# Optimization experiments

Measured on AMD Instinct MI355X. Metric: run time of the kernel, lower is better.

Reference implementation:

```python
"""One inference step (two trunk layers) of a hybrid recurrent decoder whose every layer is a single
mixer sub-layer made of four parallel head groups: S5 | HGRN2 | GLA | RetNet, each widened with a SiLU gate path.
The prompt group and the sample group share the same weights.

Inputs:
  x_prompt (BATCH, SEQ, D_MODEL), x_sample (DEC_BATCH, DEC_SEQ, D_MODEL)
  state_s5_re, state_s5_im : (DEPTH, DEC_BATCH, S5_GROUPS, S5_STATE)   complex S5 state (real / imag)
  state_hgrn               : (DEPTH, DEC_BATCH, HG_HEADS, HG_DK, HG_DV)
  state_gla                : (DEPTH, DEC_BATCH, GLA_HEADS, GLA_DK, GLA_DV)
  state_ret                : (DEPTH, DEC_BATCH, RET_HEADS, RET_DK, RET_DV)
  weights stacked over DEPTH (see setup_inputs).
Output tuple:
  (y_prompt (BATCH, SEQ, D_MODEL), y_sample (DEC_BATCH, DEC_SEQ, D_MODEL),
   new_s5_re_p, new_s5_im_p, new_hgrn_p, new_gla_p, new_ret_p      -- leading dims (DEPTH, BATCH),
   new_s5_re_s, new_s5_im_s, new_hgrn_s, new_gla_s, new_ret_s      -- leading dims (DEPTH, DEC_BATCH))
"""
import math
import jax
import jax.numpy as jnp
from jax import lax
import numpy as np

D_MODEL = 1024
BATCH = 8
SEQ = 2048
DEPTH = 2
DEC_BATCH = 128
DEC_SEQ = 1
PAST_LEN = 16384

MIX_WIDTH = D_MODEL
BRANCH = MIX_WIDTH // 4
S5_CH = 16
S5_GROUPS = BRANCH // S5_CH
S5_STATE = 64
HG_HEADS = 4
HG_DK = BRANCH // HG_HEADS
HG_DV = BRANCH // HG_HEADS
GLA_HEADS = 4
GLA_DK = BRANCH // (2 * GLA_HEADS)
GLA_DV = BRANCH // GLA_HEADS
GLA_LOWRANK = 16
GLA_TAU = 16.0
RET_HEADS = 4
RET_DK = BRANCH // (2 * RET_HEADS)
RET_DV = BRANCH // RET_HEADS
GATED_CHUNK = 16
RET_CHUNK = 64
ROPE_BASE = 10000.0
EPS = 1e-6
SPLIT_WIDTHS = (BRANCH, BRANCH,
                BRANCH, BRANCH, BRANCH, BRANCH,
                GLA_HEADS * GLA_DK, GLA_HEADS * GLA_DK, BRANCH, GLA_LOWRANK, BRANCH,
                RET_HEADS * RET_DK, RET_HEADS * RET_DK, BRANCH, BRANCH)
N_IN = sum(SPLIT_WIDTHS)


def rmsnorm(x, w):
    xf = x.astype(jnp.float32)
    y = xf * lax.rsqrt(jnp.mean(xf * xf, axis=-1, keepdims=True) + EPS)
    return (y * w.astype(jnp.float32)).astype(x.dtype)


def split_heads(t, n_heads):
    b, l, w = t.shape
    return t.reshape(b, l, n_heads, w // n_heads).transpose(0, 2, 1, 3)


def merge_heads(t):
    b, h, l, d = t.shape
    return t.transpose(0, 2, 1, 3).reshape(b, l, h * d)


def head_rmsnorm(o, g):
    h, d = o.shape[1], o.shape[3]
    y = o * lax.rsqrt(jnp.mean(o * o, axis=-1, keepdims=True) + EPS)
    return y * g.astype(jnp.float32).reshape(h, 1, d)


def head_layernorm(o, g):
    h, d = o.shape[1], o.shape[3]
    c = o - jnp.mean(o, axis=-1, keepdims=True)
    y = c * lax.rsqrt(jnp.mean(c * c, axis=-1, keepdims=True) + EPS)
    return y * g.astype(jnp.float32).reshape(h, 1, d)


def rotary(t, pos):
    half = t.shape[-1] // 2
    inv = ROPE_BASE ** (-jnp.arange(half, dtype=jnp.float32) / half)
    ang = pos.astype(jnp.float32)[:, None] * inv[None, :]
    cos, sin = jnp.cos(ang), jnp.sin(ang)
    t1, t2 = t[..., :half], t[..., half:]
    return jnp.concatenate([t1 * cos - t2 * sin, t1 * sin + t2 * cos], axis=-1)


def s5_branch(u, s0_re, s0_im, lam_re, lam_im, log_step, b_re, b_im, c_re, c_im, d_skip, w_glu):
    bn, l, _ = u.shape
    uf = u.reshape(bn, l, S5_GROUPS, S5_CH)
    lr = lam_re.astype(jnp.float32)
    li = lam_im.astype(jnp.float32)
    step = jnp.exp(log_step.astype(jnp.float32))[:, None]
    mag = jnp.exp(lr * step)
    ab_re = mag * jnp.cos(li * step)
    ab_im = mag * jnp.sin(li * step)
    den = lr * lr + li * li
    nr = ab_re - 1.0
    f_re = (nr * lr + ab_im * li) / den
    f_im = (ab_im * lr - nr * li) / den
    br = b_re.astype(jnp.float32)
    bi = b_im.astype(jnp.float32)
    bb_re = f_re[..., None] * br - f_im[..., None] * bi
    bb_im = f_re[..., None] * bi + f_im[..., None] * br
    bu_re = jnp.einsum('blgc,gpc->blgp', uf, bb_re)
    bu_im = jnp.einsum('blgc,gpc->blgp', uf, bb_im)
    a_re = jnp.broadcast_to(ab_re, bu_re.shape)
    a_im = jnp.broadcast_to(ab_im, bu_im.shape)

    def combine(e1, e2):
        a1r, a1i, b1r, b1i = e1
        a2r, a2i, b2r, b2i = e2
        return (a2r * a1r - a2i * a1i, a2r * a1i + a2i * a1r,
                a2r * b1r - a2i * b1i + b2r, a2r * b1i + a2i * b1r + b2i)

    _, _, s_re, s_im = lax.associative_scan(combine, (a_re, a_im, bu_re, bu_im), axis=1)
    t1 = jnp.arange(1, l + 1, dtype=jnp.float32)[:, None, None]
    pm = jnp.exp(lr * step * t1)
    pa = li * step * t1
    p_re = pm * jnp.cos(pa)
    p_im = pm * jnp.sin(pa)
    s0r = s0_re[:, None]
    s0i = s0_im[:, None]
    s_re = s_re + p_re * s0r - p_im * s0i
    s_im = s_im + p_re * s0i + p_im * s0r
    y = (jnp.einsum('blgp,gcp->blgc', s_re, c_re.astype(jnp.float32))
         - jnp.einsum('blgp,gcp->blgc', s_im, c_im.astype(jnp.float32))
         + uf * d_skip.astype(jnp.float32).reshape(S5_GROUPS, S5_CH))
    y = jax.nn.gelu(y.reshape(bn, l, BRANCH))
    y = y * jax.nn.sigmoid(jnp.einsum('blc,cn->bln', y, w_glu.astype(jnp.float32)))
    return y, s_re[:, -1], s_im[:, -1]


def gated_chunk_scan(q, k, v, g, s0):
    bn, h, l, dk = q.shape
    dv = v.shape[-1]
    c = math.gcd(l, GATED_CHUNK)
    n = l // c
    causal = jnp.tril(jnp.ones((c, c), dtype=bool))[:, :, None]

    def to_chunks(t):
        return jnp.moveaxis(t.reshape(bn, h, n, c, t.shape[-1]), 2, 0)

    def step(S, inp):
        qc, kc, vc, gc = inp
        b = jnp.cumsum(gc, axis=2)
        diff = b[:, :, :, None, :] - b[:, :, None, :, :]
        w = jnp.where(causal, jnp.exp(jnp.where(causal, diff, 0.0)), 0.0)
        att = jnp.einsum('bhtk,bhsk,bhtsk->bhts', qc, kc, w)
        o = (jnp.einsum('bhtk,bhkv->bhtv', qc * jnp.exp(b), S)
             + jnp.einsum('bhts,bhsv->bhtv', att, vc))
        b_last = b[:, :, -1:, :]
        S = (S * jnp.exp(b_last)[:, :, 0, :, None]
             + jnp.einsum('bhsk,bhsv->bhkv', kc * jnp.exp(b_last - b), vc))
        return S, o

    S, o = lax.scan(step, s0, (to_chunks(q), to_chunks(k), to_chunks(v), to_chunks(g)))
    return jnp.moveaxis(o, 0, 2).reshape(bn, h, l, dv), S


def retention_chunk_scan(q, k, v, s0):
    bn, h, l, dk = q.shape
    dv = v.shape[-1]
    c = math.gcd(l, RET_CHUNK)
    n = l // c
    log_gamma = jnp.log1p(-jnp.exp2(-5.0 - jnp.arange(h, dtype=jnp.float32)))
    idx = jnp.arange(c, dtype=jnp.float32)
    rel = idx[:, None] - idx[None, :]
    causal = rel >= 0
    decay = jnp.where(causal, jnp.exp(jnp.where(causal, rel, 0.0)[None] * log_gamma[:, None, None]), 0.0)
    inner = jnp.exp((idx[None, :] + 1.0) * log_gamma[:, None])
    kdec = jnp.exp((c - 1.0 - idx[None, :]) * log_gamma[:, None])
    cdec = jnp.exp(c * log_gamma)

    def to_chunks(t):
        return jnp.moveaxis(t.reshape(bn, h, n, c, t.shape[-1]), 2, 0)

    def step(S, inp):
        qc, kc, vc = inp
        o_inter = jnp.einsum('bhtk,bhkv->bhtv', qc, S) * inner[None, :, :, None]
        scores = jnp.einsum('bhtk,bhsk->bhts', qc, kc) * decay[None]
        o = o_inter + jnp.einsum('bhts,bhsv->bhtv', scores, vc)
        S = (S * cdec[None, :, None, None]
             + jnp.einsum('bhsk,bhsv->bhkv', kc * kdec[None, :, :, None], vc))
        return S, o

    S, o = lax.scan(step, s0, (to_chunks(q), to_chunks(k), to_chunks(v)))
    return jnp.moveaxis(o, 0, 2).reshape(bn, h, l, dv), S


def mixer_layer(x, pos, s5_re0, s5_im0, hg0, gla0, ret0, lb, p):
    f32 = jnp.float32
    h = rmsnorm(x, p['norm_w'])
    proj = jnp.einsum('bld,dn->bln', h, p['w_in']).astype(f32)
    offs = [int(o) for o in np.cumsum(SPLIT_WIDTHS)[:-1]]
    (s5_u, s5_z, hg_q, hg_f, hg_i, hg_z, gla_q, gla_k, gla_v, gla_lr, gla_z,
     ret_q, ret_k, ret_v, ret_z) = jnp.split(proj, offs, axis=-1)

    y_s5, s5_re, s5_im = s5_branch(s5_u, s5_re0.astype(f32), s5_im0.astype(f32), p['s5_lam_re'], p['s5_lam_im'],
                                   p['s5_log_step'], p['s5_b_re'], p['s5_b_im'], p['s5_c_re'], p['s5_c_im'],
                                   p['s5_d'], p['s5_w_glu'])

    lbh = lb.reshape(HG_HEADS, 1, HG_DK)
    log_f = jnp.logaddexp(jnp.log(lbh), jnp.log1p(-lbh) + jax.nn.log_sigmoid(split_heads(hg_f, HG_HEADS)))
    o_hg, hg_new = gated_chunk_scan(split_heads(hg_q, HG_HEADS), -jnp.expm1(log_f),
                                    split_heads(hg_i, HG_HEADS), log_f, hg0.astype(f32))
    y_hg = merge_heads(head_rmsnorm(o_hg, p['hgrn_norm_w']))

    g_gla = jax.nn.log_sigmoid(jnp.einsum('blr,rn->bln', gla_lr, p['gla_w_gate_up'].astype(f32))
                               + p['gla_b_gate'].astype(f32)) / GLA_TAU
    o_gla, gla_new = gated_chunk_scan(split_heads(gla_q, GLA_HEADS) * GLA_DK ** -0.5,
                                      split_heads(gla_k, GLA_HEADS), split_heads(gla_v, GLA_HEADS),
                                      split_heads(g_gla, GLA_HEADS), gla0.astype(f32))
    y_gla = merge_heads(head_rmsnorm(o_gla, p['gla_norm_w']))

    rq = rotary(split_heads(ret_q, RET_HEADS), pos)
    rk = rotary(split_heads(ret_k, RET_HEADS), pos) * RET_DK ** -0.5
    o_ret, ret_new = retention_chunk_scan(rq, rk, split_heads(ret_v, RET_HEADS), ret0.astype(f32))
    y_ret = merge_heads(head_layernorm(o_ret, p['ret_norm_w']))

    mix = jnp.concatenate([y_s5 * jax.nn.silu(s5_z), y_hg * jax.nn.silu(hg_z),
                           y_gla * jax.nn.silu(gla_z), y_ret * jax.nn.silu(ret_z)], axis=-1)
    out = jnp.einsum('bln,nd->bld', mix, p['w_out'].astype(f32))
    return x + out.astype(x.dtype), (s5_re, s5_im, hg_new, gla_new, ret_new)


def setup_inputs(seed: int = 0) -> dict:
    key = jax.random.key(seed)
    ks = jax.random.split(key, 26)
    f32 = jnp.float32
    nrm = lambda k, s, sc: jax.random.normal(k, s, f32) * sc
    lam_re = -0.5 * jnp.exp(nrm(ks[14], (DEPTH, S5_GROUPS, S5_STATE), 0.05))
    lam_im = math.pi * jnp.arange(S5_STATE, dtype=f32)[None, None, :] + nrm(ks[15], (DEPTH, S5_GROUPS, S5_STATE), 0.05)
    log_step = math.log(1e-3) + jax.random.uniform(ks[16], (DEPTH, S5_GROUPS), f32) * (math.log(1e-1) - math.log(1e-3))
    return {
        'x_prompt': nrm(ks[0], (BATCH, SEQ, D_MODEL), 1.0),
        'x_sample': nrm(ks[1], (DEC_BATCH, DEC_SEQ, D_MODEL), 1.0),
        'state_s5_re': nrm(ks[2], (DEPTH, DEC_BATCH, S5_GROUPS, S5_STATE), 0.5),
        'state_s5_im': nrm(ks[3], (DEPTH, DEC_BATCH, S5_GROUPS, S5_STATE), 0.5),
        'state_hgrn': nrm(ks[4], (DEPTH, DEC_BATCH, HG_HEADS, HG_DK, HG_DV), 0.3),
        'state_gla': nrm(ks[5], (DEPTH, DEC_BATCH, GLA_HEADS, GLA_DK, GLA_DV), 0.3),
        'state_ret': nrm(ks[6], (DEPTH, DEC_BATCH, RET_HEADS, RET_DK, RET_DV), 0.3),
        'norm_w': 1.0 + nrm(ks[7], (DEPTH, D_MODEL), 0.02),
        'final_norm_w': 1.0 + nrm(ks[8], (D_MODEL,), 0.02),
        'w_in': nrm(ks[9], (DEPTH, D_MODEL, N_IN), D_MODEL ** -0.5),
        'w_out': nrm(ks[10], (DEPTH, MIX_WIDTH, D_MODEL), MIX_WIDTH ** -0.5),
        's5_lam_re': lam_re,
        's5_lam_im': lam_im,
        's5_log_step': log_step,
        's5_b_re': nrm(ks[11], (DEPTH, S5_GROUPS, S5_STATE, S5_CH), (2 * S5_CH) ** -0.5),
        's5_b_im': nrm(ks[12], (DEPTH, S5_GROUPS, S5_STATE, S5_CH), (2 * S5_CH) ** -0.5),
        's5_c_re': nrm(ks[13], (DEPTH, S5_GROUPS, S5_CH, S5_STATE), (2 * S5_STATE) ** -0.5),
        's5_c_im': nrm(ks[17], (DEPTH, S5_GROUPS, S5_CH, S5_STATE), (2 * S5_STATE) ** -0.5),
        's5_d': nrm(ks[18], (DEPTH, BRANCH), 1.0),
        's5_w_glu': nrm(ks[19], (DEPTH, BRANCH, BRANCH), BRANCH ** -0.5),
        'hgrn_lb_logits': nrm(ks[20], (DEPTH, HG_HEADS * HG_DK), 1.0),
        'hgrn_norm_w': 1.0 + nrm(ks[21], (DEPTH, BRANCH), 0.02),
        'gla_w_gate_up': nrm(ks[22], (DEPTH, GLA_LOWRANK, GLA_HEADS * GLA_DK), GLA_LOWRANK ** -0.5),
        'gla_b_gate': nrm(ks[23], (DEPTH, GLA_HEADS * GLA_DK), 0.1),
        'gla_norm_w': 1.0 + nrm(ks[24], (DEPTH, BRANCH), 0.02),
        'ret_norm_w': 1.0 + nrm(ks[25], (DEPTH, BRANCH), 0.02),
    }


def reference(x_prompt, x_sample, state_s5_re, state_s5_im, state_hgrn, state_gla, state_ret,
              norm_w, final_norm_w, w_in, w_out, s5_lam_re, s5_lam_im, s5_log_step,
              s5_b_re, s5_b_im, s5_c_re, s5_c_im, s5_d, s5_w_glu, hgrn_lb_logits, hgrn_norm_w,
              gla_w_gate_up, gla_b_gate, gla_norm_w, ret_norm_w):
    f32 = jnp.float32
    bp, lp = x_prompt.shape[0], x_prompt.shape[1]
    ls = x_sample.shape[1]
    pos_p = jnp.arange(lp)
    pos_s = PAST_LEN + jnp.arange(ls)
    lb_all = jnp.cumsum(jax.nn.softmax(hgrn_lb_logits.astype(f32), axis=0), axis=0)
    lb_all = lb_all - lb_all[0:1]

    xp, xs = x_prompt, x_sample
    new_p = ([], [], [], [], [])
    new_s = ([], [], [], [], [])
    for l in range(DEPTH):
        p = {
            'norm_w': norm_w[l], 'w_in': w_in[l], 'w_out': w_out[l],
            's5_lam_re': s5_lam_re[l], 's5_lam_im': s5_lam_im[l], 's5_log_step': s5_log_step[l],
            's5_b_re': s5_b_re[l], 's5_b_im': s5_b_im[l], 's5_c_re': s5_c_re[l], 's5_c_im': s5_c_im[l],
            's5_d': s5_d[l], 's5_w_glu': s5_w_glu[l], 'hgrn_norm_w': hgrn_norm_w[l],
            'gla_w_gate_up': gla_w_gate_up[l], 'gla_b_gate': gla_b_gate[l], 'gla_norm_w': gla_norm_w[l],
            'ret_norm_w': ret_norm_w[l],
        }
        xp, st_p = mixer_layer(xp, pos_p,
                               jnp.zeros((bp, S5_GROUPS, S5_STATE), f32), jnp.zeros((bp, S5_GROUPS, S5_STATE), f32),
                               jnp.zeros((bp, HG_HEADS, HG_DK, HG_DV), f32),
                               jnp.zeros((bp, GLA_HEADS, GLA_DK, GLA_DV), f32),
                               jnp.zeros((bp, RET_HEADS, RET_DK, RET_DV), f32),
                               lb_all[l], p)
        xs, st_s = mixer_layer(xs, pos_s, state_s5_re[l], state_s5_im[l], state_hgrn[l], state_gla[l],
                               state_ret[l], lb_all[l], p)
        for i in range(5):
            new_p[i].append(st_p[i])
            new_s[i].append(st_s[i])
    y_prompt = rmsnorm(xp, final_norm_w)
    y_sample = rmsnorm(xs, final_norm_w)
    return (y_prompt, y_sample,
            jnp.stack(new_p[0]), jnp.stack(new_p[1]), jnp.stack(new_p[2]), jnp.stack(new_p[3]), jnp.stack(new_p[4]),
            jnp.stack(new_s[0]), jnp.stack(new_s[1]), jnp.stack(new_s[2]), jnp.stack(new_s[3]), jnp.stack(new_s[4]))
```

## Files before the change

kernel.hip:

```cpp
#include <hip/hip_runtime.h>
#include <cstdio>
#include <cstdint>
namespace pg8 {
#define PG8_LAS __attribute__((address_space(3)))
typedef unsigned short bf16_t;
typedef short bf16x8 __attribute__((ext_vector_type(8)));
typedef float f32x4 __attribute__((ext_vector_type(4)));
typedef unsigned u32x4 __attribute__((ext_vector_type(4)));
constexpr int BM = 256, BK = 64, HALF = 128, HTB = HALF * BK * 2  , STAGE_BYTES = 8 * HTB, NXCD = 8, WGM = 8;

__host__ __device__ __forceinline__ int lds_byte(int r, int c) { const int st = (r >> 4) * 2 + (c >> 5), rr = r & 15, cc = c & 31, ob = rr * 64 + cc * 2; return st * 1024 + (ob ^ (((ob >> 9) & 1) << 5)); }
__host__ __device__ __forceinline__ void stage_rc(int b, int& R, int& C) { const int st = b / 1024, sb = b % 1024, swz = sb ^ (((sb >> 9) & 1) << 5); R = (st >> 1) * 16 + swz / 64; C = (st & 1) * 32 + (swz % 64) / 2; }
__host__ __device__ __forceinline__ int perm32(int rho) { const int n = rho >> 4, i = rho & 15; return 8 * (i >> 2) + 4 * n + (i & 3); }

struct Unit { int pm, pn; };
struct Gemm { const bf16_t* A; const bf16_t* Bt; int M, N, K; };

struct StaticOrder {
    int nM, nN, nwg, G, c;
    __host__ __device__ __forceinline__ void init(int M, int N, int G_, int c_) { nM = M / BM; nN = N / BM; nwg = nM * nN; G = G_; c = c_; }
    __host__ __device__ __forceinline__ bool next(int i, Unit& u) const {
        const long L = (long)i * G + c; if (L >= nwg) return false;
        int wgid = (int)L; { const int q = nwg / NXCD, r = nwg % NXCD, xcd = wgid % NXCD, off = wgid / NXCD; wgid = (xcd < r ? xcd * (q + 1) : r * (q + 1) + (xcd - r) * q) + off; }
        const int nig = WGM * nN, gid = wgid / nig, fm = gid * WGM, gsz = (nM - fm) < WGM ? (nM - fm) : WGM;
        u.pm = fm + ((wgid % nig) % gsz); u.pn = (wgid % nig) / gsz; return true;
    }
    __device__ __forceinline__ void a_ready(const Unit&) const {}
    __device__ __forceinline__ void done(const Unit&) const {}
};
__device__ __forceinline__ unsigned cvt_pk_bf16(float lo, float hi) { unsigned r; asm volatile("v_cvt_pk_bf16_f32 %0, %1, %2" : "=v"(r) : "v"(lo), "v"(hi)); return r; }
template <class Epi, class Sched, bool ALIGN_EPI = false, bool SP2 = false>
__device__ __forceinline__ void gemm_phase(PG8_LAS unsigned char* lds, const Gemm g, const Sched& S, const Epi& E) {
    int tid_ = threadIdx.x; asm volatile("" : "+v"(tid_)); const int tid = tid_, wid = __builtin_amdgcn_readfirstlane(tid >> 6), lane = tid & 63, wr = wid >> 2, wc = wid & 3, fr = lane & 15, fq = lane >> 4;
    const int K = g.K, nt = K / BK;
    unsigned voffA[2], voffB[2];
#pragma unroll
    for (int i = 0; i < 2; ++i) { int R, C; stage_rc(tid * 16 + i * 8192, R, C); const int Rb = Epi::PERM ? ((R & ~31) + perm32(R & 31)) : R;
        voffA[i] = (unsigned)(R * K + C) * 2u; voffB[i] = (unsigned)(Rb * K + C) * 2u; }
    const size_t kstep = (size_t)(BK * 2);
    const size_t hstep = (size_t)HALF * K * 2;
    const size_t tstep = 2 * hstep;
    const unsigned ldsw = (unsigned)wid * 1024u;
    const int aoff = lds_byte(wr * 64 + fr, fq * 8), boff = lds_byte(wc * 32 + fr, fq * 8);
#define PG8_SA(b, h) (((b) * 2 + (h)) * HTB)
#define PG8_SB(b, h) ((4 + (b) * 2 + (h)) * HTB)
#define PG8_STAGE(bufoff, gbase, voff) do { _Pragma("unroll") for (int _i = 0; _i < 2; ++_i) \
        __builtin_amdgcn_global_load_lds((const unsigned*)((const char*)(gbase) + (voff)[_i]), (PG8_LAS unsigned*)(lds + (bufoff) + ldsw + _i * 8192), 16, 0, 0); } while (0)
#define PG8_LDA(dst, b, h) do { _Pragma("unroll") for (int m = 0; m < 4; ++m) _Pragma("unroll") for (int k = 0; k < 2; ++k) dst[m][k] = *(const PG8_LAS bf16x8*)(lds + PG8_SA(b, h) + aoff + m * 2048 + k * 1024); } while (0)
#define PG8_LDB(dst, b, h) do { _Pragma("unroll") for (int n = 0; n < 2; ++n) _Pragma("unroll") for (int k = 0; k < 2; ++k) dst[n][k] = *(const PG8_LAS bf16x8*)(lds + PG8_SB(b, h) + boff + n * 2048 + k * 1024); } while (0)
#define PG8_MMA(ai, bj, At, Bt) do { __builtin_amdgcn_s_setprio(1); _Pragma("unroll") for (int m = 0; m < 4; ++m) _Pragma("unroll") for (int n = 0; n < 2; ++n) _Pragma("unroll") for (int k = 0; k < 2; ++k) \
        acc[ai][bj][m][n] = __builtin_amdgcn_mfma_f32_16x16x32_bf16(Bt[n][k], At[m][k], acc[ai][bj][m][n], 0, 0, 0); __builtin_amdgcn_s_setprio(0); } while (0)
#define PG8_WAIT_V(n) asm volatile("s_waitcnt vmcnt(" #n ")" ::: "memory")
#define PG8_WAIT_L(n) asm volatile("s_waitcnt lgkmcnt(" #n ")" ::: "memory")
#define PG8_BAR __builtin_amdgcn_s_barrier()
#define PG8_SCHED __builtin_amdgcn_sched_barrier(0)
    Unit cur, nxt; int ui = 0;
    if (!S.next(0, cur)) return;
    f32x4 acc[2][2][4][2];
#pragma unroll
    for (int a = 0; a < 2; ++a)
#pragma unroll
        for (int b = 0; b < 2; ++b)
#pragma unroll
            for (int m = 0; m < 4; ++m)
#pragma unroll
                for (int n = 0; n < 2; ++n) acc[a][b][m][n] = (f32x4){0.f, 0.f, 0.f, 0.f};
    bf16x8 At[4][2], B0[2][2], B1[2][2];
    const char* cA = (const char*)g.A + (size_t)cur.pm * tstep; const char* cB = (const char*)g.Bt + (size_t)cur.pn * tstep;
    S.a_ready(cur);
    if constexpr (SP2) {
        PG8_STAGE(PG8_SB(0, 0), cB, voffB); PG8_STAGE(PG8_SB(0, 1), cB + hstep, voffB); PG8_STAGE(PG8_SA(0, 0), cA, voffA); PG8_STAGE(PG8_SA(0, 1), cA + hstep, voffA);
        if (wr == 1) PG8_BAR;
        PG8_WAIT_V(2); PG8_BAR;
        PG8_STAGE(PG8_SB(1, 0), cB + kstep, voffB); PG8_STAGE(PG8_SA(1, 0), cA + kstep, voffA); PG8_STAGE(PG8_SB(1, 1), cB + hstep + kstep, voffB);
        PG8_WAIT_V(6); PG8_BAR;
    } else {
        PG8_STAGE(PG8_SB(0, 0), cB, voffB); PG8_STAGE(PG8_SA(0, 0), cA, voffA); PG8_STAGE(PG8_SB(0, 1), cB + hstep, voffB); PG8_STAGE(PG8_SA(0, 1), cA + hstep, voffA);
        if (wr == 1) PG8_BAR;
        PG8_WAIT_V(4); PG8_BAR;
        PG8_STAGE(PG8_SB(1, 0), cB + kstep, voffB); PG8_STAGE(PG8_SA(1, 0), cA + kstep, voffA); PG8_STAGE(PG8_SB(1, 1), cB + hstep + kstep, voffB);
        PG8_WAIT_V(6); PG8_BAR;
    }
    for (;;) {
        const bool has_next = S.next(ui + 1, nxt);
        const char* nA = has_next ? (const char*)g.A + (size_t)nxt.pm * tstep : cA; const char* nB = has_next ? (const char*)g.Bt + (size_t)nxt.pn * tstep : cB;
        for (int t = 0; t < nt; t += 2) {
            const bool last = (t == nt - 2);
            const char* a1 = cA + (size_t)(t + 1) * kstep;
            const char* a2 = last ? nA : cA + (size_t)(t + 2) * kstep; const char* b2 = last ? nB : cB + (size_t)(t + 2) * kstep;
            const char* a3 = a2 + kstep; const char* b3 = b2 + kstep;
            if (last && has_next) S.a_ready(nxt);
            if constexpr (SP2) {
            PG8_LDB(B0, 0, 0); PG8_LDB(B1, 0, 1); PG8_SCHED; PG8_LDA(At, 0, 0); PG8_STAGE(PG8_SA(1, 1), a1 + hstep, voffA);
            PG8_WAIT_V(8); PG8_WAIT_L(0); PG8_BAR; PG8_MMA(0, 0, At, B0); PG8_MMA(0, 1, At, B1); PG8_BAR; PG8_SCHED;
            PG8_LDA(At, 0, 1); PG8_STAGE(PG8_SB(0, 0), b2, voffB); PG8_STAGE(PG8_SB(0, 1), b2 + hstep, voffB); PG8_STAGE(PG8_SA(0, 0), a2, voffA);
            PG8_WAIT_V(8); PG8_WAIT_L(0); PG8_BAR; PG8_MMA(1, 0, At, B0); PG8_MMA(1, 1, At, B1); PG8_BAR; PG8_SCHED;
            PG8_LDB(B0, 1, 0); PG8_LDB(B1, 1, 1); PG8_SCHED; PG8_LDA(At, 1, 0); PG8_STAGE(PG8_SA(0, 1), a2 + hstep, voffA);
            PG8_WAIT_V(8); PG8_WAIT_L(0); PG8_BAR; PG8_MMA(0, 0, At, B0); PG8_MMA(0, 1, At, B1); PG8_BAR; PG8_SCHED;
            PG8_LDA(At, 1, 1); PG8_STAGE(PG8_SB(1, 0), b3, voffB); PG8_STAGE(PG8_SB(1, 1), b3 + hstep, voffB); PG8_STAGE(PG8_SA(1, 0), a3, voffA);
            PG8_WAIT_V(8); PG8_WAIT_L(0); PG8_BAR; PG8_MMA(1, 0, At, B0); PG8_MMA(1, 1, At, B1); PG8_BAR; PG8_SCHED;
            } else {
            PG8_LDB(B0, 0, 0); PG8_SCHED; PG8_LDA(At, 0, 0); PG8_STAGE(PG8_SA(1, 1), a1 + hstep, voffA);
            PG8_WAIT_L(8); PG8_BAR; PG8_WAIT_L(0); PG8_MMA(0, 0, At, B0); PG8_BAR; PG8_SCHED;
            PG8_LDB(B1, 0, 1); PG8_STAGE(PG8_SB(0, 0), b2, voffB);
            PG8_BAR; PG8_WAIT_L(0); PG8_MMA(0, 1, At, B1); PG8_BAR;
            PG8_LDA(At, 0, 1); PG8_STAGE(PG8_SA(0, 0), a2, voffA);
            PG8_BAR; PG8_WAIT_L(0); PG8_MMA(1, 0, At, B0); PG8_BAR; PG8_SCHED;
            PG8_STAGE(PG8_SB(0, 1), b2 + hstep, voffB);
            PG8_WAIT_V(6); PG8_BAR; PG8_MMA(1, 1, At, B1); PG8_BAR;
            PG8_LDB(B0, 1, 0); PG8_SCHED; PG8_LDA(At, 1, 0); PG8_STAGE(PG8_SA(0, 1), a2 + hstep, voffA);
            PG8_WAIT_L(8); PG8_BAR; PG8_WAIT_L(0); PG8_MMA(0, 0, At, B0); PG8_BAR; PG8_SCHED;
            PG8_LDB(B1, 1, 1); PG8_STAGE(PG8_SB(1, 0), b3, voffB);
            PG8_BAR; PG8_WAIT_L(0); PG8_MMA(0, 1, At, B1); PG8_BAR;
            PG8_LDA(At, 1, 1); PG8_STAGE(PG8_SA(1, 0), a3, voffA);
            PG8_BAR; PG8_WAIT_L(0); PG8_MMA(1, 0, At, B0); PG8_BAR; PG8_SCHED;
            PG8_STAGE(PG8_SB(1, 1), b3 + hstep, voffB);
            PG8_WAIT_V(6); PG8_BAR; PG8_MMA(1, 1, At, B1); PG8_BAR;
            }
        }
        if constexpr (ALIGN_EPI) { if (wr == 0) PG8_BAR; }
        if constexpr (!Epi::AFTER_DRAIN) { E(acc, cur, wr, wc, fr, fq); S.done(cur); }
        if (!has_next) break;
#pragma unroll
        for (int a = 0; a < 2; ++a)
#pragma unroll
            for (int b = 0; b < 2; ++b)
#pragma unroll
                for (int m = 0; m < 4; ++m)
#pragma unroll
                    for (int n = 0; n < 2; ++n) acc[a][b][m][n] = (f32x4){0.f, 0.f, 0.f, 0.f};
        cur = nxt; cA = nA; cB = nB; ++ui;
        if constexpr (ALIGN_EPI) { if (wr == 1) PG8_BAR; }
    }
    PG8_WAIT_V(0);
    if constexpr (!ALIGN_EPI) { if (wr == 0) PG8_BAR; }
    PG8_BAR;
    if constexpr (Epi::AFTER_DRAIN) { E.fused(acc, cur, wr, wc, fr, fq, lds, wid, lane); S.done(cur); }
#undef PG8_SA
#undef PG8_SB
#undef PG8_STAGE
#undef PG8_LDA
#undef PG8_LDB
#undef PG8_MMA
#undef PG8_WAIT_V
#undef PG8_WAIT_L
#undef PG8_BAR
#undef PG8_SCHED
}
}

#ifndef MK_N_LAUNCHES
#define MK_N_LAUNCHES 1
#endif
constexpr int N_PHASES = 12;
#ifndef DUP_MASK
#define DUP_MASK 0
#endif
#define NREP(k) ((((DUP_MASK) >> (k)) & 1) ? 2 : 1)
constexpr int N_LAUNCHES = MK_N_LAUNCHES;
constexpr int NWAVES = 8;
constexpr int DM = 1024, NBATCH = 8, SEQ = 2048, TP = NBATCH * SEQ, NS = 128, TT = TP + NS;
constexpr int NPROJ = 3072;
constexpr int NIN = 3088;
constexpr int CH = 64, NCH = SEQ / CH, NBC = NBATCH * NCH;
constexpr float EPS = 1e-6f;
constexpr int POS_S = 16384;
constexpr int C_S5U = 0, C_S5Z = 256, C_HGQ = 512, C_HGF = 768, C_HGI = 1024, C_HGZ = 1280, C_GLQ = 1536, C_GLK = 1664, C_GLV = 1792, C_GLZ = 2048, C_RTQ = 2304, C_RTK = 2432, C_RTV = 2560, C_RTZ = 2816;
enum { I_XP = 0, I_XS, I_S5RE, I_S5IM, I_SHG, I_SGLA, I_SRET, I_NORMW, I_FNORMW, I_WIN, I_WOUT, I_LAMRE, I_LAMIM, I_LOGSTEP, I_BRE, I_BIM, I_CRE, I_CIM, I_S5D, I_WGLU, I_LBLOG, I_HGNW, I_GLWUP, I_GLB, I_GLNW, I_RTNW, N_INPUTS };
constexpr size_t O_YP = 0, O_YS = O_YP + (size_t)TP * DM, O_S5RE_P = O_YS + (size_t)NS * DM, O_S5IM_P = O_S5RE_P + 2 * 8 * 1024, O_HG_P = O_S5IM_P + 2 * 8 * 1024,
    O_GLA_P = O_HG_P + 2 * 8 * 16384, O_RET_P = O_GLA_P + 2 * 8 * 8192, O_S5RE_S = O_RET_P + 2 * 8 * 8192, O_S5IM_S = O_S5RE_S + 2 * 128 * 1024, O_HG_S = O_S5IM_S + 2 * 128 * 1024,
    O_GLA_S = O_HG_S + (size_t)2 * 128 * 16384, O_RET_S = O_GLA_S + (size_t)2 * 128 * 8192, O_END = O_RET_S + (size_t)2 * 128 * 8192;

constexpr size_t MiB = 1u << 20;
constexpr size_t WS_CTL = 0, CTL_ZERO_BYTES = 64 * 1024;
constexpr size_t WS_WIN = 2 * MiB;
constexpr size_t WS_WOUT = 14 * MiB;
constexpr size_t WS_WLR = 18 * MiB;
constexpr size_t WS_WGLU = WS_WLR + 64 * 1024;
constexpr size_t WS_BBT = WS_WGLU + 256 * 1024;
constexpr size_t WS_CCN = WS_BBT + 128 * 1024;
constexpr size_t WS_S5A = WS_CCN + 128 * 1024;
constexpr size_t WS_LB = WS_S5A + 32 * 1024;
constexpr size_t WS_ROT = WS_LB + 4 * 1024;
constexpr size_t WS_XB = 20 * MiB;
constexpr size_t WS_ROWSS = 53 * MiB;
constexpr size_t WS_ROWSS_S = WS_ROWSS + (size_t)TP * 16 * 4;
constexpr size_t WS_LR = 55 * MiB;
constexpr size_t WS_PROJ = 57 * MiB;
constexpr size_t WS_MIX = 154 * MiB;
constexpr size_t WS_SLOC = 187 * MiB;
constexpr size_t WS_DEC = 219 * MiB;
constexpr size_t WS_S5LOC = 220 * MiB;
constexpr size_t WS_END = 224 * MiB;
static_assert(WS_ROT + 2 * 2048 * 16 * 4 + 256 <= WS_XB && WS_XB + (size_t)TT * DM * 2 <= WS_ROWSS && WS_ROWSS_S + 128 * 32 * 4 <= WS_LR && WS_LR + (size_t)TT * 16 * 4 <= WS_PROJ, "ws map");
static_assert(WS_PROJ + (size_t)TT * NPROJ * 2 <= WS_MIX && WS_MIX + (size_t)TT * DM * 2 <= WS_SLOC && WS_SLOC + (size_t)NBC * 32768 * 4 <= WS_DEC && WS_DEC + (size_t)NBC * 512 * 4 <= WS_S5LOC && WS_S5LOC + (size_t)NBC * 2048 * 4 <= WS_END, "ws map");
constexpr int CW_BAR = 4096;

constexpr int RING_BYTES = 131072;
constexpr int LDSCTL_OFF = RING_BYTES, MISC_OFF = LDSCTL_OFF + 320;
constexpr int LDS_BYTES = 147456;

#define LAS __attribute__((address_space(3)))
typedef unsigned short bf16;
typedef short bf16x8 __attribute__((ext_vector_type(8)));
typedef short bf16x4 __attribute__((ext_vector_type(4)));
typedef float f32x4 __attribute__((ext_vector_type(4)));
typedef float f32x2 __attribute__((ext_vector_type(2)));
typedef float f32x16 __attribute__((ext_vector_type(16)));
typedef unsigned u32x4 __attribute__((ext_vector_type(4)));
typedef unsigned u32x2 __attribute__((ext_vector_type(2)));
#define RLX_AGENT __ATOMIC_RELAXED, __HIP_MEMORY_SCOPE_AGENT
#define LDS_WAIT() asm volatile("s_waitcnt lgkmcnt(0)" ::: "memory")
#define VM_WAIT() asm volatile("s_waitcnt vmcnt(0)" ::: "memory")

__device__ __forceinline__ void bsync() { __builtin_amdgcn_fence(__ATOMIC_RELEASE, "workgroup"); __builtin_amdgcn_s_barrier(); __builtin_amdgcn_fence(__ATOMIC_ACQUIRE, "workgroup"); }
__device__ __forceinline__ unsigned f2bf(float f) { unsigned u = __builtin_bit_cast(unsigned, f); return (u + 0x7fffu + ((u >> 16) & 1u)) >> 16; }
__device__ __forceinline__ unsigned pk2(float lo, float hi) { return f2bf(lo) | (f2bf(hi) << 16); }
__device__ __forceinline__ float bf2f(short b) { return __builtin_bit_cast(float, ((unsigned)(unsigned short)b) << 16); }
__device__ __forceinline__ u32x4 pack8(const float* v) { u32x4 w; w.x = pk2(v[0], v[1]); w.y = pk2(v[2], v[3]); w.z = pk2(v[4], v[5]); w.w = pk2(v[6], v[7]); return w; }
__device__ __forceinline__ float sigmoidf_(float x) { return 1.0f / (1.0f + __expf(-x)); }
__device__ __forceinline__ float siluf_(float x) { return x / (1.0f + __expf(-x)); }
__device__ __forceinline__ float logsigmoidf_(float x) { return fminf(x, 0.f) - log1pf(__expf(-fabsf(x))); }
__device__ __forceinline__ float gelu_tanh(float x) { const float u = 0.7978845608028654f * (x + 0.044715f * x * x * x); return 0.5f * x * (1.0f + tanhf(u)); }
__device__ __forceinline__ float wave_sum(float v) {
#pragma unroll
    for (int o = 1; o < 64; o <<= 1) v += __shfl_xor(v, o);
    return v;
}

#define XB_TMO      128
#define XB_XCNT(j)  (256  + 64 * (j))
#define XB_XSUB(j)  (1280 + 64 * (j))
#define XB_XGEN(j)  (2304 + 64 * (j))
#define XB_TOP      3328
#define XB_TOPGEN   3392
#define XCD_BAR_WORDS 3456
#define XB_SPIN_CAP (1u << 18)
__device__ __forceinline__ unsigned xb_ld(unsigned* p)              { return __hip_atomic_load(p, __ATOMIC_RELAXED, __HIP_MEMORY_SCOPE_AGENT); }
__device__ __forceinline__ unsigned xb_add(unsigned* p, unsigned v) { return __hip_atomic_fetch_add(p, v, __ATOMIC_RELAXED, __HIP_MEMORY_SCOPE_AGENT); }
__device__ __forceinline__ unsigned xb_xcc_id() { return (unsigned)__builtin_amdgcn_s_getreg((3 << 11) | 20) & 0xFu; }
#define XB_SPIN(cond, bar) do { unsigned _sp = 0; while (cond) { __builtin_amdgcn_s_sleep(1); \
    if ((++_sp & 255u) == 0u) { if (xb_ld(&(bar)[XB_TMO])) break; if (_sp > XB_SPIN_CAP) { atomicAdd(&(bar)[XB_TMO], 1u); break; } } } } while (0)
struct XcdBarrier { unsigned* bar; unsigned x; volatile LAS unsigned* st; };
__device__ __forceinline__ XcdBarrier xcd_barrier_post(unsigned* bar, volatile LAS unsigned* st) {
    XcdBarrier b; b.bar = bar; b.x = xb_xcc_id(); b.st = st;
    if (threadIdx.x == 0) (void)xb_add(&bar[XB_XCNT(b.x)], 1u);
    return b;
}
__device__ __forceinline__ void xcd_barrier_complete(unsigned* bar, unsigned x, unsigned& nloc, unsigned& nx) {
    const unsigned G = gridDim.x * gridDim.y * gridDim.z;
    unsigned sum, cnt, mine, sp = 0u;
    for (;;) {
        sum = 0u; cnt = 0u; mine = 0u;
#pragma unroll
        for (unsigned j = 0; j < 16; ++j) { const unsigned c = xb_ld(&bar[XB_XCNT(j)]); sum += c; cnt += (c > 0u) ? 1u : 0u; mine = (j == x) ? c : mine; }
        if (sum == G) break;
        __builtin_amdgcn_s_sleep(1);
        if ((++sp & 255u) == 0u) { if (xb_ld(&bar[XB_TMO])) break; if (sp > XB_SPIN_CAP) { atomicAdd(&bar[XB_TMO], 1u); break; } }
    }
    nloc = mine > 0u ? mine : 1u; nx = cnt > 0u ? cnt : 1u;
}
__device__ __forceinline__ void xcd_barrier(const XcdBarrier& b) {
    asm volatile("s_waitcnt vmcnt(0)" ::: "memory");
    bsync();
    if (threadIdx.x == 0) {
        unsigned* bar = b.bar;
        __builtin_amdgcn_s_waitcnt(0);
        unsigned nloc = b.st[0], nx = b.st[1];
        if (nloc == 0u) { xcd_barrier_complete(bar, b.x, nloc, nx); b.st[0] = nloc; b.st[1] = nx; }
        const unsigned old = xb_add(&bar[XB_XSUB(b.x)], 1u);
        const unsigned gen = old / nloc;
        if (old + 1u == (gen + 1u) * nloc) {
            __builtin_amdgcn_fence(__ATOMIC_RELEASE, "agent");
            asm volatile("s_waitcnt vmcnt(0)" ::: "memory");
            const unsigned og = xb_add(&bar[XB_TOP], 1u);
            const unsigned tg = og / nx;
            if (og + 1u == (tg + 1u) * nx) xb_add(&bar[XB_TOPGEN], 1u);
            else XB_SPIN(xb_ld(&bar[XB_TOPGEN]) == tg, bar);
            __builtin_amdgcn_fence(__ATOMIC_ACQUIRE, "agent");
            xb_add(&bar[XB_XGEN(b.x)], 1u);
            asm volatile("s_waitcnt vmcnt(0)" ::: "memory");
        } else {
            XB_SPIN(xb_ld(&bar[XB_XGEN(b.x)]) == gen, bar);
            __builtin_amdgcn_fence(__ATOMIC_ACQUIRE, "agent");
            asm volatile("s_waitcnt vmcnt(0)" ::: "memory");
        }
    }
    bsync();
}

struct Args { const float* in[N_INPUTS]; float* out; unsigned char* ws; int ph_lo, ph_hi, li, pad; };
#define KARG (F.kp)
#define INP(i) ((const float*)KARG->in[i])
#define OUTP ((float*)KARG->out)
#define WSP ((unsigned char*)KARG->ws)
#define P_WIN ((bf16*)(WSP + WS_WIN))
#define P_WOUT ((bf16*)(WSP + WS_WOUT))
#define P_WLR ((bf16*)(WSP + WS_WLR))
#define P_WGLU ((bf16*)(WSP + WS_WGLU))
#define P_BBT ((bf16*)(WSP + WS_BBT))
#define P_CCN ((bf16*)(WSP + WS_CCN))
#define P_XB ((bf16*)(WSP + WS_XB))
#define P_PROJ ((bf16*)(WSP + WS_PROJ))
#define P_MIX ((bf16*)(WSP + WS_MIX))
#define P_S5A ((float*)(WSP + WS_S5A))
#define P_LB ((float*)(WSP + WS_LB))
#define P_ROT ((float*)(WSP + WS_ROT))
#define P_ROWSS ((float*)(WSP + WS_ROWSS))
#define P_ROWSS_S ((float*)(WSP + WS_ROWSS_S))
#define P_LR ((float*)(WSP + WS_LR))
#define P_SLOC ((float*)(WSP + WS_SLOC))
#define P_DEC ((float*)(WSP + WS_DEC))
#define P_S5LOC ((float*)(WSP + WS_S5LOC))
typedef const __attribute__((address_space(4))) Args* KargPtr;
struct Frame { LAS unsigned char* lds; int tid, lane, wave, G, bid; KargPtr kp; };
__device__ __forceinline__ Frame fresh(const Frame& F0) {
    Frame R; R.lds = F0.lds; int t = F0.tid; asm volatile("" : "+v"(t)); R.tid = t; R.lane = t & 63; R.wave = __builtin_amdgcn_readfirstlane(t >> 6);
    int g = F0.G, b = F0.bid; asm volatile("" : "+s"(g), "+s"(b)); R.G = g; R.bid = b;
    KargPtr p = F0.kp; asm volatile("" : "+s"(p)); R.kp = p; return R;
}

namespace pg8 {
struct EpiProj {
    static constexpr bool PERM = true, AFTER_DRAIN = false;
    bf16_t* O; const float* rowss;
    __device__ __forceinline__ void operator()(const f32x4 (&acc)[2][2][4][2], const Unit& u, int wr, int wc, int fr, int fq) const {
        const int row0 = u.pm * BM + wr * 64 + fr, col0 = u.pn * BM + wc * 32 + 8 * fq;
#pragma unroll
        for (int ai = 0; ai < 2; ++ai)
#pragma unroll
            for (int m = 0; m < 4; ++m) {
                const int row = row0 + ai * HALF + m * 16;
                const f32x4* rp = (const f32x4*)(rowss + (size_t)row * 16);
                const f32x4 p0 = rp[0], p1 = rp[1], p2 = rp[2], p3 = rp[3];
                const float ss = ((p0[0] + p0[1]) + (p0[2] + p0[3])) + ((p1[0] + p1[1]) + (p1[2] + p1[3])) + ((p2[0] + p2[1]) + (p2[2] + p2[3])) + ((p3[0] + p3[1]) + (p3[2] + p3[3]));
                const float rstd = 1.0f / sqrtf(ss * (1.0f / 1024.0f) + 1e-6f);
                bf16_t* rowp = O + (size_t)row * 3072 + col0;
#pragma unroll
                for (int bj = 0; bj < 2; ++bj) { const f32x4 v0 = acc[ai][bj][m][0] * rstd, v1 = acc[ai][bj][m][1] * rstd;
                    u32x4 w; w.x = cvt_pk_bf16(v0[0], v0[1]); w.y = cvt_pk_bf16(v0[2], v0[3]); w.z = cvt_pk_bf16(v1[0], v1[1]); w.w = cvt_pk_bf16(v1[2], v1[3]);
                    *(u32x4*)(rowp + bj * HALF) = w; }
            }
    }
};
struct EpiRes {
    static constexpr bool PERM = false, AFTER_DRAIN = false;
    const float* base; float* xo; bf16_t* xb; float* rowss;
    __device__ __forceinline__ void operator()(const f32x4 (&acc)[2][2][4][2], const Unit& u, int wr, int wc, int fr, int fq) const {
        const int row0 = u.pm * BM + wr * 64 + fr, col0 = u.pn * BM + wc * 32 + 4 * fq;
#pragma unroll
        for (int ai = 0; ai < 2; ++ai)
#pragma unroll
            for (int m = 0; m < 4; ++m) {
                const int row = row0 + ai * HALF + m * 16; const size_t off = (size_t)row * 1024 + col0; float ss = 0.f;
#pragma unroll
                for (int bj = 0; bj < 2; ++bj)
#pragma unroll
                    for (int n = 0; n < 2; ++n) { const f32x4 bs = *(const f32x4*)(base + off + bj * HALF + n * 16); const f32x4 o = bs + acc[ai][bj][m][n];
                        *(f32x4*)(xo + off + bj * HALF + n * 16) = o; ss += (o[0] * o[0] + o[1] * o[1]) + (o[2] * o[2] + o[3] * o[3]);
                        if (xb) { typedef unsigned u32x2v __attribute__((ext_vector_type(2))); u32x2v w; w.x = cvt_pk_bf16(o[0], o[1]); w.y = cvt_pk_bf16(o[2], o[3]); *(u32x2v*)(xb + off + bj * HALF + n * 16) = w; } }
                ss += __shfl_xor(ss, 16); ss += __shfl_xor(ss, 32);
                if (fq == 0) rowss[(size_t)row * 16 + u.pn * 4 + wc] = ss;
                asm volatile("" ::: "memory");
            }
    }
};
}

__device__ __forceinline__ f32x4 tile16(const LAS bf16* A, int lda, const LAS bf16* Bt, int ldb, int K, int lane) {
    const LAS bf16* ap = A + (lane & 15) * lda + 8 * (lane >> 4);
    const LAS bf16* bp = Bt + (lane & 15) * ldb + 8 * (lane >> 4);
    f32x4 acc = {0.f, 0.f, 0.f, 0.f};
    for (int k0 = 0; k0 < K; k0 += 32) {
        const bf16x8 a = *(const LAS bf16x8*)(ap + k0), b = *(const LAS bf16x8*)(bp + k0);
        acc = __builtin_amdgcn_mfma_f32_16x16x32_bf16(a, b, acc, 0, 0, 0);
    }
    return acc;
}

template <int NT>
__device__ __forceinline__ void small_unit(const bf16* A, const bf16* Bt, int wave, int lane, f32x4 (&acc)[NT]) {
    const bf16* ap = A + (size_t)(16 * wave + (lane & 15)) * 1024 + 8 * (lane >> 4);
    const bf16* bp = Bt + (size_t)(lane & 15) * 1024 + 8 * (lane >> 4);
#pragma unroll
    for (int n = 0; n < NT; ++n) acc[n] = (f32x4){0.f, 0.f, 0.f, 0.f};
#pragma unroll 4
    for (int ks = 0; ks < 32; ++ks) {
        const bf16x8 a = *(const bf16x8*)(ap + 32 * ks);
#pragma unroll
        for (int n = 0; n < NT; ++n) { const bf16x8 b = *(const bf16x8*)(bp + (size_t)n * 16 * 1024 + 32 * ks); acc[n] = __builtin_amdgcn_mfma_f32_16x16x32_bf16(b, a, acc[n], 0, 0, 0); }
    }
}

__device__ __forceinline__ void p0_transpose_item(const float* W, int ldw, int k0, int nsrc0, const float* ks, bf16* WT, int ldt, int ndst0, int nkeep, LAS float* scr, int lane) {
#pragma unroll 8
    for (int i = 0; i < 32; ++i) { const int kk = 2 * i + (lane >> 5); float v = W[(size_t)(k0 + kk) * ldw + nsrc0 + (lane & 31)]; if (ks) v *= ks[k0 + kk]; scr[kk * 33 + (lane & 31)] = v; }
    LDS_WAIT();
    const int c = lane & 7;
#pragma unroll
    for (int j = 0; j < 4; ++j) { const int n = (lane >> 3) + 8 * j; const LAS float* s = scr + (8 * c) * 33 + n;
        u32x4 o; o.x = pk2(s[0 * 33], s[1 * 33]); o.y = pk2(s[2 * 33], s[3 * 33]); o.z = pk2(s[4 * 33], s[5 * 33]); o.w = pk2(s[6 * 33], s[7 * 33]);
        if (n < nkeep) *(u32x4*)(WT + (size_t)(ndst0 + n) * ldt + k0 + 8 * c) = o; }
    LDS_WAIT();
}

__device__ __forceinline__ void p0_prologue(const Frame& F0, int parts) {
    const Frame F = fresh(F0);
    LAS float* scr = (LAS float*)(F.lds + F.wave * 16384);
    const int gw = F.bid * NWAVES + F.wave, NGW = F.G * NWAVES, lane = F.lane;
    constexpr int I_IN = 16 * 96, I_LRI = 16, I_OUT = 16 * 32, I_GLU = 4 * 8, PER_L = I_IN + I_LRI + I_OUT + I_GLU;
    if (parts & 1)
    for (int it = gw; it < 2 * PER_L; it += NGW) {
        const int l = it / PER_L; int r = it % PER_L;
        const float* win = INP(I_WIN) + (size_t)l * 1024 * NIN; const float* nw = INP(I_NORMW) + l * 1024;
        if (r < I_IN) { const int kb = r / 96, nb = r % 96, n0 = 32 * nb, ns = n0 < 2048 ? n0 : n0 + 16;
            p0_transpose_item(win, NIN, 64 * kb, ns, nw, P_WIN + (size_t)l * NPROJ * 1024, 1024, n0, 32, scr, lane); continue; } r -= I_IN;
        if (r < I_LRI) { p0_transpose_item(win, NIN, 64 * r, 2048, nw, P_WLR + (size_t)l * 16 * 1024, 1024, 0, 16, scr, lane); continue; } r -= I_LRI;
        if (r < I_OUT) { const int kb = r / 32, nb = r % 32;
            p0_transpose_item(INP(I_WOUT) + (size_t)l * 1024 * 1024, 1024, 64 * kb, 32 * nb, nullptr, P_WOUT + (size_t)l * 1024 * 1024, 1024, 32 * nb, 32, scr, lane); continue; } r -= I_OUT;
        { const int kb = r / 8, nb = r % 8;
            p0_transpose_item(INP(I_WGLU) + (size_t)l * 256 * 256, 256, 64 * kb, 32 * nb, nullptr, P_WGLU + (size_t)l * 256 * 256, 256, 32 * nb, 32, scr, lane); }
    }
    if (parts & 2)
    for (int m = gw; m < TT; m += NGW) {
        const float* xrow = m < TP ? INP(I_XP) + (size_t)m * DM : INP(I_XS) + (size_t)(m - TP) * DM;
        const f32x4* xr = (const f32x4*)xrow + lane;
        f32x4 v[4]; float s = 0.f;
#pragma unroll
        for (int j = 0; j < 4; ++j) { v[j] = xr[64 * j]; s += (v[j][0] * v[j][0] + v[j][1] * v[j][1]) + (v[j][2] * v[j][2] + v[j][3] * v[j][3]); }
        s = wave_sum(s);
        u32x2* o8 = (u32x2*)(P_XB + (size_t)m * DM) + lane;
#pragma unroll
        for (int j = 0; j < 4; ++j) { u32x2 w; w.x = pk2(v[j][0], v[j][1]); w.y = pk2(v[j][2], v[j][3]); o8[64 * j] = w; }
        if (m < TP) { if (lane < 16) P_ROWSS[(size_t)m * 16 + lane] = lane == 0 ? s : 0.f; }
        else { if (lane < 32) P_ROWSS_S[(size_t)(m - TP) * 32 + lane] = lane == 0 ? s : 0.f; }
    }
    const int gt = F.bid * 512 + F.tid, NGT = F.G * 512;
    if (parts & 4)
    for (int i = gt; i < 2 * 16 * 64; i += NGT) {
        const int l = i >> 10, g = (i >> 6) & 15, p = i & 63;
        const float lr = INP(I_LAMRE)[i], li = INP(I_LAMIM)[i], step = expf(INP(I_LOGSTEP)[l * 16 + g]);
        const float mag = expf(lr * step), are = mag * cosf(li * step), aim = mag * sinf(li * step);
        const float den = lr * lr + li * li, nr = are - 1.0f;
        const float fre = (nr * lr + aim * li) / den, fim = (aim * lr - nr * li) / den;
        const float m64 = expf(lr * step * 64.f), a64r = m64 * cosf(li * step * 64.f), a64i = m64 * sinf(li * step * 64.f);
        float* sa = P_S5A + (size_t)i * 4; sa[0] = are; sa[1] = aim; sa[2] = a64r; sa[3] = a64i;
        const float* bre = INP(I_BRE) + (size_t)i * 16; const float* bim = INP(I_BIM) + (size_t)i * 16;
        bf16* bb = P_BBT + (size_t)(l * 16 + g) * 128 * 16;
        for (int c = 0; c < 16; ++c) { const float br = bre[c], bi = bim[c];
            bb[(p) * 16 + c] = (bf16)f2bf(fre * br - fim * bi); bb[(64 + p) * 16 + c] = (bf16)f2bf(fre * bi + fim * br); }
        const float* cre = INP(I_CRE) + (size_t)(l * 16 + g) * 16 * 64; const float* cim = INP(I_CIM) + (size_t)(l * 16 + g) * 16 * 64;
        bf16* cc = P_CCN + (size_t)(l * 16 + g) * 16 * 128;
        for (int c = 0; c < 16; ++c) { cc[c * 128 + p] = (bf16)f2bf(cre[c * 64 + p]); cc[c * 128 + 64 + p] = (bf16)f2bf(-cim[c * 64 + p]); }
    }
    if (parts & 4)
    for (int i = gt; i < 256; i += NGT) { const float l0 = INP(I_LBLOG)[i], l1 = INP(I_LBLOG)[256 + i]; P_LB[i] = 0.f; P_LB[256 + i] = 1.0f / (1.0f + expf(l0 - l1)); }
    if (parts & 4)
    for (int i = gt; i < 2049 * 16; i += NGT) { const int pos = i >> 4, j = i & 15; const float inv = powf(10000.0f, -(float)j / 16.0f);
        const float ang = (pos < 2048 ? (float)pos : (float)POS_S) * inv; P_ROT[i] = cosf(ang); P_ROT[2049 * 16 + i] = sinf(ang); }
}

__device__ __forceinline__ float rstd_prompt(const Frame& F, int row) {
    const f32x4* rp = (const f32x4*)(P_ROWSS + (size_t)row * 16); const f32x4 p0 = rp[0], p1 = rp[1], p2 = rp[2], p3 = rp[3];
    const float ss = ((p0[0] + p0[1]) + (p0[2] + p0[3])) + ((p1[0] + p1[1]) + (p1[2] + p1[3])) + ((p2[0] + p2[1]) + (p2[2] + p2[3])) + ((p3[0] + p3[1]) + (p3[2] + p3[3]));
    return 1.0f / sqrtf(ss * (1.0f / 1024.0f) + EPS);
}
__device__ __forceinline__ float rstd_sample(const Frame& F, int srow) {
    const f32x4* rp = (const f32x4*)(P_ROWSS_S + (size_t)srow * 32); float ss = 0.f;
#pragma unroll
    for (int i = 0; i < 8; ++i) { const f32x4 p = rp[i]; ss += (p[0] + p[1]) + (p[2] + p[3]); }
    return 1.0f / sqrtf(ss * (1.0f / 1024.0f) + EPS);
}
constexpr int N_G1_SMALL = 129 + 96;
__device__ __forceinline__ void g1_small_unit(const Frame& F0, int l, int u) {
    const Frame F = fresh(F0);
    const int wave = F.wave, lane = F.lane, r = lane & 15, q = lane >> 4;
    if (u <= 128) {
        const int row0 = u * 128;
        f32x4 acc[1];
        small_unit<1>(P_XB + (size_t)row0 * 1024, P_WLR + (size_t)l * 16 * 1024, wave, lane, acc);
        const int row = row0 + 16 * wave + r;
        const float rs = row < TP ? rstd_prompt(F, row) : rstd_sample(F, row - TP);
        *(f32x4*)(P_LR + (size_t)row * 16 + 4 * q) = acc[0] * rs;
    } else {
        const int c0 = (u - 129) * 32;
        f32x4 acc[2];
        small_unit<2>(P_XB + (size_t)TP * 1024, P_WIN + (size_t)l * NPROJ * 1024 + (size_t)c0 * 1024, wave, lane, acc);
        const int srow = 16 * wave + r; const float rs = rstd_sample(F, srow);
#pragma unroll
        for (int n = 0; n < 2; ++n) { const f32x4 v = acc[n] * rs; u32x2 w; w.x = pk2(v[0], v[1]); w.y = pk2(v[2], v[3]);
            *(u32x2*)(P_PROJ + (size_t)(TP + srow) * NPROJ + c0 + 16 * n + 4 * q) = w; }
    }
}
__device__ __forceinline__ void g2_small_unit(const Frame& F0, int l, int u) {
    const Frame F = fresh(F0);
    const int wave = F.wave, lane = F.lane, r = lane & 15, q = lane >> 4, c0 = u * 32;
    f32x4 acc[2];
    small_unit<2>(P_MIX + (size_t)TP * 1024, P_WOUT + (size_t)l * 1024 * 1024 + (size_t)c0 * 1024, wave, lane, acc);
    const int srow = 16 * wave + r;
    const float* base = (l == 0 ? INP(I_XS) : OUTP + O_YS) + (size_t)srow * 1024;
    float* xo = OUTP + O_YS + (size_t)srow * 1024; float ss = 0.f;
#pragma unroll
    for (int n = 0; n < 2; ++n) { const int c = c0 + 16 * n + 4 * q; const f32x4 o = *(const f32x4*)(base + c) + acc[n];
        *(f32x4*)(xo + c) = o; ss += (o[0] * o[0] + o[1] * o[1]) + (o[2] * o[2] + o[3] * o[3]);
        if (l == 0) { u32x2 w; w.x = pk2(o[0], o[1]); w.y = pk2(o[2], o[3]); *(u32x2*)(P_XB + (size_t)(TP + srow) * 1024 + c) = w; } }
    ss += __shfl_xor(ss, 16); ss += __shfl_xor(ss, 32);
    if (q == 0) P_ROWSS_S[(size_t)srow * 32 + u] = ss;
}

template <int BR, int PH>
__device__ __forceinline__ void att_item(const Frame& F0, int l, int b, int ch, int h) {
    const Frame F = fresh(F0);
    constexpr int DK = (BR == 0) ? 64 : 32, NG = DK / 8, KS = DK + 64;
    constexpr int QOFF = BR == 0 ? C_HGQ : (BR == 1 ? C_GLQ : C_RTQ), KOFF = BR == 0 ? C_HGF : (BR == 1 ? C_GLK : C_RTK), VOFF = BR == 0 ? C_HGI : (BR == 1 ? C_GLV : C_RTV), ZOFF = BR == 0 ? C_HGZ : (BR == 1 ? C_GLZ : C_RTZ);
    constexpr int SOFF = BR == 0 ? 0 : (BR == 1 ? 16384 : 24576), DOFF = BR == 0 ? 0 : (BR == 1 ? 256 : 384);
    LAS unsigned char* L = F.lds;
    LAS float* GB = (LAS float*)(L + 0);
    LAS float* SEGT = (LAS float*)(L + 16384);
    LAS bf16* A1 = (LAS bf16*)(L + 20480);
    LAS bf16* B1 = (LAS bf16*)(L + 37888);
    LAS bf16* QH = (LAS bf16*)(L + 55296);
    LAS bf16* KH = (LAS bf16*)(L + 64512);
    LAS float* OB = (LAS float*)(L + 55296);
    LAS bf16* KT = (LAS bf16*)(L + 87552);
    LAS bf16* VT = (LAS bf16*)(L + 96768);
    const int tid = F.tid, lane = F.lane, wave = F.wave;
    const size_t row0 = (size_t)b * SEQ + (size_t)ch * CH;
    const bf16* proj = P_PROJ;
    bsync();
    const bool act = tid < 64 * NG;
    const int t = tid / NG, kg = tid % NG;
    float qv[8], kv[8], gv[8];
    if (act) {
        const bf16* pr = proj + (row0 + t) * NPROJ;
        if (BR == 0) {
            const bf16x8 qq = *(const bf16x8*)(pr + QOFF + h * 64 + 8 * kg), ff = *(const bf16x8*)(pr + KOFF + h * 64 + 8 * kg);
            const float* lbp = P_LB + l * 256 + h * 64 + 8 * kg;
#pragma unroll
            for (int j = 0; j < 8; ++j) { const float x = bf2f(ff[j]), lb = lbp[j], sg = 1.0f / (1.0f + expf(-x)), f = lb + (1.0f - lb) * sg;
                gv[j] = fmaxf(logf(f), -60.f); kv[j] = (1.0f - lb) / (1.0f + expf(x)); qv[j] = bf2f(qq[j]); }
        } else if (BR == 1) {
            const bf16x8 qq = *(const bf16x8*)(pr + QOFF + h * 32 + 8 * kg), kk = *(const bf16x8*)(pr + KOFF + h * 32 + 8 * kg);
            const f32x4* lrp = (const f32x4*)(P_LR + (row0 + t) * 16);
            const f32x4 l0 = lrp[0], l1 = lrp[1], l2 = lrp[2], l3 = lrp[3];
            const float lrv[16] = {l0[0], l0[1], l0[2], l0[3], l1[0], l1[1], l1[2], l1[3], l2[0], l2[1], l2[2], l2[3], l3[0], l3[1], l3[2], l3[3]};
            const float* wup = INP(I_GLWUP) + (size_t)l * 16 * 128 + h * 32 + 8 * kg; const float* bg = INP(I_GLB) + l * 128 + h * 32 + 8 * kg;
            float pre[8];
#pragma unroll
            for (int j = 0; j < 8; ++j) pre[j] = bg[j];
#pragma unroll
            for (int r = 0; r < 16; ++r) { const f32x4 w0 = *(const f32x4*)(wup + r * 128), w1 = *(const f32x4*)(wup + r * 128 + 4);
#pragma unroll
                for (int j = 0; j < 4; ++j) { pre[j] += lrv[r] * w0[j]; pre[4 + j] += lrv[r] * w1[j]; } }
#pragma unroll
            for (int j = 0; j < 8; ++j) { gv[j] = logsigmoidf_(pre[j]) * (1.0f / 16.0f); qv[j] = bf2f(qq[j]) * 0.17677669529663687f; kv[j] = bf2f(kk[j]); }
        } else {
            const bf16x8 qo = *(const bf16x8*)(pr + QOFF + h * 32 + 8 * kg), qp = *(const bf16x8*)(pr + QOFF + h * 32 + 8 * (kg ^ 2));
            const bf16x8 ko = *(const bf16x8*)(pr + KOFF + h * 32 + 8 * kg), kp = *(const bf16x8*)(pr + KOFF + h * 32 + 8 * (kg ^ 2));
            const int pos = ch * CH + t;
            const float* rc = P_ROT + (size_t)pos * 16 + 8 * (kg & 1); const float* rsn = P_ROT + 2049 * 16 + (size_t)pos * 16 + 8 * (kg & 1);
            const float lg = log1pf(-exp2f(-5.0f - (float)h));
#pragma unroll
            for (int j = 0; j < 8; ++j) { const float c = rc[j], s = rsn[j], a = bf2f(qo[j]), pq = bf2f(qp[j]), bk = bf2f(ko[j]), pk = bf2f(kp[j]);
                qv[j] = kg < 2 ? a * c - pq * s : pq * s + a * c;
                kv[j] = (kg < 2 ? bk * c - pk * s : pk * s + bk * c) * 0.17677669529663687f; gv[j] = lg; }
        }
        *(f32x4*)(GB + t * DK + 8 * kg) = (f32x4){gv[0], gv[1], gv[2], gv[3]}; *(f32x4*)(GB + t * DK + 8 * kg + 4) = (f32x4){gv[4], gv[5], gv[6], gv[7]};
    }
    bsync();
    {
        constexpr int RPS = DK / 8;
        const int k = tid % DK, seg = tid / DK; float s = 0.f;
#pragma unroll
        for (int r = 0; r < RPS; ++r) { const int idx = (seg * RPS + r) * DK + k; s += GB[idx]; GB[idx] = s; }
        SEGT[seg * DK + k] = s;
        bsync();
        float pre = 0.f;
        for (int s2 = 0; s2 < seg; ++s2) pre += SEGT[s2 * DK + k];
#pragma unroll
        for (int r = 0; r < RPS; ++r) { const int idx = (seg * RPS + r) * DK + k; GB[idx] += pre; }
    }
    bsync();
    const int tv = tid >> 3, vg = tid & 7;
    const bf16x8 vv = *(const bf16x8*)(proj + (row0 + tv) * NPROJ + VOFF + h * 64 + 8 * vg);
    float* sl = P_SLOC + ((size_t)(b * NCH + ch) * 32768 + SOFF + (size_t)h * DK * 64);
    if (PH == 2) {
        if (act) {
            const f32x4 b0 = *(const LAS f32x4*)(GB + t * DK + 8 * kg), b1 = *(const LAS f32x4*)(GB + t * DK + 8 * kg + 4);
            const f32x4 e0 = *(const LAS f32x4*)(GB + 63 * DK + 8 * kg), e1 = *(const LAS f32x4*)(GB + 63 * DK + 8 * kg + 4);
            const float bt[8] = {b0[0], b0[1], b0[2], b0[3], b1[0], b1[1], b1[2], b1[3]}, bl[8] = {e0[0], e0[1], e0[2], e0[3], e1[0], e1[1], e1[2], e1[3]};
#pragma unroll
            for (int j = 0; j < 8; ++j) KT[(8 * kg + j) * 72 + t] = (bf16)f2bf(kv[j] * expf(bl[j] - bt[j]));
        }
#pragma unroll
        for (int j = 0; j < 8; ++j) VT[(8 * vg + j) * 72 + tv] = (bf16)vv[j];
        if (tid < DK) P_DEC[(size_t)(b * NCH + ch) * 512 + DOFF + h * DK + tid] = expf(GB[63 * DK + tid]);
        bsync();
        constexpr int NTL = (DK / 16) * 4;
        for (int T = wave; T < NTL; T += 8) { const int ki = T >> 2, vj = T & 3;
            const f32x4 d = tile16(KT + 16 * ki * 72, 72, VT + 16 * vj * 72, 72, 64, lane);
#pragma unroll
            for (int r = 0; r < 4; ++r) sl[(16 * ki + 4 * (lane >> 4) + r) * 64 + 16 * vj + (lane & 15)] = d[r]; }
    } else {
        if (act) {
            const f32x4 b0 = *(const LAS f32x4*)(GB + t * DK + 8 * kg), b1 = *(const LAS f32x4*)(GB + t * DK + 8 * kg + 4);
            const float bt[8] = {b0[0], b0[1], b0[2], b0[3], b1[0], b1[1], b1[2], b1[3]};
            const int it = t >> 4; float o8[8];
#pragma unroll
            for (int j = 0; j < 8; ++j) o8[j] = qv[j] * expf(bt[j]);
            *(LAS u32x4*)(A1 + t * 136 + 8 * kg) = pack8(o8);
#pragma unroll
            for (int i = 0; i < 4; ++i) {
                if (i >= it) {
                    float br[8];
                    if (i == 0) {
#pragma unroll
                        for (int j = 0; j < 8; ++j) br[j] = 0.f;
                    } else { const f32x4 r0 = *(const LAS f32x4*)(GB + (16 * i - 1) * DK + 8 * kg), r1 = *(const LAS f32x4*)(GB + (16 * i - 1) * DK + 8 * kg + 4);
                        br[0] = r0[0]; br[1] = r0[1]; br[2] = r0[2]; br[3] = r0[3]; br[4] = r1[0]; br[5] = r1[1]; br[6] = r1[2]; br[7] = r1[3]; }
                    if (i == it) {
#pragma unroll
                        for (int j = 0; j < 8; ++j) o8[j] = qv[j] * expf(bt[j] - br[j]);
                        *(LAS u32x4*)(QH + t * 72 + 8 * kg) = pack8(o8);
                    }
#pragma unroll
                    for (int j = 0; j < 8; ++j) o8[j] = kv[j] * expf(fminf(br[j] - bt[j], 80.f));
                    *(LAS u32x4*)(KH + (8 * i * (i + 1) + t) * 72 + 8 * kg) = pack8(o8);
                }
            }
        }
#pragma unroll
        for (int j = 0; j < 8; ++j) B1[(8 * vg + j) * 136 + DK + tv] = (bf16)vv[j];
        for (int idx = tid; idx < DK * 64; idx += 512) { const int k = idx >> 6, v = idx & 63; B1[v * 136 + k] = (bf16)f2bf(sl[idx]); }
        bsync();
#pragma unroll
        for (int e = 0; e < 2; ++e) { const int T = 2 * wave + e, i = T >> 2, j = T & 3;
            f32x4 d = {0.f, 0.f, 0.f, 0.f};
            if (j <= i) d = tile16(QH + 16 * i * 72, 72, KH + (8 * i * (i + 1) + 16 * j) * 72, 72, DK, lane);
#pragma unroll
            for (int r = 0; r < 4; ++r) { const int tt = 4 * (lane >> 4) + r, ss = lane & 15; const float val = (j < i || (j == i && ss <= tt)) ? d[r] : 0.f;
                A1[(16 * i + tt) * 136 + DK + 16 * j + ss] = (bf16)f2bf(val); } }
        bsync();
#pragma unroll
        for (int e = 0; e < 2; ++e) { const int T = 2 * wave + e, ti = T >> 2, vj = T & 3;
            const f32x4 d = tile16(A1 + 16 * ti * 136, 136, B1 + 16 * vj * 136, 136, KS, lane);
#pragma unroll
            for (int r = 0; r < 4; ++r) OB[(16 * ti + 4 * (lane >> 4) + r) * 68 + 16 * vj + (lane & 15)] = d[r]; }
        bsync();
        {
            const int tr = tid >> 3, sg = tid & 7;
            const f32x4 o0 = *(const LAS f32x4*)(OB + tr * 68 + 8 * sg), o1 = *(const LAS f32x4*)(OB + tr * 68 + 8 * sg + 4);
            float o[8] = {o0[0], o0[1], o0[2], o0[3], o1[0], o1[1], o1[2], o1[3]};
            if (BR == 2) { float s = 0.f;
#pragma unroll
                for (int j = 0; j < 8; ++j) s += o[j];
                s += __shfl_xor(s, 1); s += __shfl_xor(s, 2); s += __shfl_xor(s, 4);
                const float mean = s * (1.0f / 64.0f);
#pragma unroll
                for (int j = 0; j < 8; ++j) o[j] -= mean; }
            float ss = 0.f;
#pragma unroll
            for (int j = 0; j < 8; ++j) ss += o[j] * o[j];
            ss += __shfl_xor(ss, 1); ss += __shfl_xor(ss, 2); ss += __shfl_xor(ss, 4);
            const float rstd = 1.0f / sqrtf(ss * (1.0f / 64.0f) + EPS);
            const float* nw = INP(BR == 0 ? I_HGNW : (BR == 1 ? I_GLNW : I_RTNW)) + l * 256 + h * 64 + 8 * sg;
            const bf16x8 zz = *(const bf16x8*)(proj + (row0 + tr) * NPROJ + ZOFF + h * 64 + 8 * sg);
#pragma unroll
            for (int j = 0; j < 8; ++j) o[j] = o[j] * rstd * nw[j] * siluf_(bf2f(zz[j]));
            *(u32x4*)(P_MIX + (row0 + tr) * 1024 + 256 * (BR + 1) + h * 64 + 8 * sg) = pack8(o);
        }
    }
}

__device__ __forceinline__ int s5idx(int t, int n) { return t * 128 + ((((n >> 3) ^ (t & 7))) << 3) + (n & 7); }
template <int PH>
__device__ __forceinline__ void s5_item(const Frame& F0, int l, int b, int ch) {
    const Frame F = fresh(F0);
    LAS unsigned char* L = F.lds;
    const int lane = F.lane, wave = F.wave;
    LAS bf16* SR = (LAS bf16*)(L + wave * 16384);
    const size_t row0 = (size_t)b * SEQ + (size_t)ch * CH;
    const bf16* proj = P_PROJ;
    bsync();
    f32x4 yacc[2][4];
#pragma unroll
    for (int rd = 0; rd < 2; ++rd) {
        const int g = wave + 8 * rd;
        const bf16* bbt = P_BBT + (size_t)(l * 16 + g) * 128 * 16;
#pragma unroll
        for (int tt = 0; tt < 2; ++tt) {
            const bf16x8 a = *(const bf16x8*)(proj + (row0 + 32 * tt + (lane & 31)) * NPROJ + C_S5U + 16 * g + 8 * (lane >> 5));
#pragma unroll
            for (int nn = 0; nn < 4; ++nn) {
                const bf16x8 bq = *(const bf16x8*)(bbt + (32 * nn + (lane & 31)) * 16 + 8 * (lane >> 5));
                f32x16 d;
#pragma unroll
                for (int i = 0; i < 16; ++i) d[i] = 0.f;
                d = __builtin_amdgcn_mfma_f32_32x32x16_bf16(a, bq, d, 0, 0, 0);
#pragma unroll
                for (int i = 0; i < 16; ++i) { const int tr = 32 * tt + (i & 3) + 8 * (i >> 2) + 4 * (lane >> 5), n = 32 * nn + (lane & 31); SR[s5idx(tr, n)] = (bf16)f2bf(d[i]); }
            }
        }
        LDS_WAIT();
        {
            const f32x4 av = *(const f32x4*)(P_S5A + (size_t)((l * 16 + g) * 64 + lane) * 4);
            const float ar = av[0], ai = av[1];
            float* s5l = P_S5LOC + ((size_t)(b * NCH + ch) * 16 + g) * 128 + 2 * lane;
            float sr = 0.f, si = 0.f;
            if (PH == 4) { const f32x2 s0 = *(const f32x2*)s5l; sr = s0[0]; si = s0[1]; }
            for (int t = 0; t < 64; ++t) {
                const int i0 = s5idx(t, lane), i1 = s5idx(t, 64 + lane);
                const float br = bf2f((short)SR[i0]), bi = bf2f((short)SR[i1]);
                const float nr = ar * sr - ai * si + br, ni = ar * si + ai * sr + bi; sr = nr; si = ni;
                if (PH == 4) { SR[i0] = (bf16)f2bf(sr); SR[i1] = (bf16)f2bf(si); }
            }
            if (PH == 2) *(f32x2*)s5l = (f32x2){sr, si};
        }
        if (PH == 4) {
            LDS_WAIT();
            const bf16* ccn = P_CCN + (size_t)(l * 16 + g) * 16 * 128;
            bf16x8 bfr[4];
#pragma unroll
            for (int ks = 0; ks < 4; ++ks) bfr[ks] = *(const bf16x8*)(ccn + (lane & 15) * 128 + 32 * ks + 8 * (lane >> 4));
#pragma unroll
            for (int ti = 0; ti < 4; ++ti) { f32x4 acc = {0.f, 0.f, 0.f, 0.f};
#pragma unroll
                for (int ks = 0; ks < 4; ++ks) { const bf16x8 afr = *(const LAS bf16x8*)(SR + s5idx(16 * ti + (lane & 15), 32 * ks + 8 * (lane >> 4)));
                    acc = __builtin_amdgcn_mfma_f32_16x16x32_bf16(bfr[ks], afr, acc, 0, 0, 0); }
                yacc[rd][ti] = acc; }
            LDS_WAIT();
        }
    }
    if (PH == 4) {
        bsync();
        LAS bf16* YB = (LAS bf16*)L;
#pragma unroll
        for (int rd = 0; rd < 2; ++rd) { const int g = wave + 8 * rd;
#pragma unroll
            for (int ti = 0; ti < 4; ++ti) { const int t = 16 * ti + (lane & 15), c0 = 16 * g + 4 * (lane >> 4);
                const bf16x4 u4 = *(const bf16x4*)(proj + (row0 + t) * NPROJ + C_S5U + c0);
                const f32x4 dsk = *(const f32x4*)(INP(I_S5D) + l * 256 + c0);
                float y[4];
#pragma unroll
                for (int j = 0; j < 4; ++j) y[j] = gelu_tanh(yacc[rd][ti][j] + dsk[j] * bf2f(u4[j]));
                u32x2 w; w.x = pk2(y[0], y[1]); w.y = pk2(y[2], y[3]);
                *(LAS u32x2*)(YB + t * 264 + c0) = w; } }
        bsync();
        const bf16* wg = P_WGLU + (size_t)l * 256 * 256;
#pragma unroll
        for (int nt = 0; nt < 2; ++nt) { const int ntile = 2 * wave + nt;
            f32x4 acc[4];
#pragma unroll
            for (int ti = 0; ti < 4; ++ti) acc[ti] = (f32x4){0.f, 0.f, 0.f, 0.f};
#pragma unroll 2
            for (int ks = 0; ks < 8; ++ks) {
                const bf16x8 bfr = *(const bf16x8*)(wg + (size_t)(16 * ntile + (lane & 15)) * 256 + 32 * ks + 8 * (lane >> 4));
#pragma unroll
                for (int ti = 0; ti < 4; ++ti) { const bf16x8 afr = *(const LAS bf16x8*)(YB + (16 * ti + (lane & 15)) * 264 + 32 * ks + 8 * (lane >> 4));
                    acc[ti] = __builtin_amdgcn_mfma_f32_16x16x32_bf16(bfr, afr, acc[ti], 0, 0, 0); }
            }
#pragma unroll
            for (int ti = 0; ti < 4; ++ti) {
                const int t = 16 * ti + (lane & 15), n0 = 16 * ntile + 4 * (lane >> 4);
                const bf16x4 y4 = *(const LAS bf16x4*)(YB + t * 264 + n0);
                const bf16x4 z4 = *(const bf16x4*)(proj + (row0 + t) * NPROJ + C_S5Z + n0);
                float o[4];
#pragma unroll
                for (int j = 0; j < 4; ++j) o[j] = bf2f(y4[j]) * sigmoidf_(acc[ti][j]) * siluf_(bf2f(z4[j]));
                u32x2 w; w.x = pk2(o[0], o[1]); w.y = pk2(o[2], o[3]);
                *(u32x2*)(P_MIX + (row0 + t) * 1024 + n0) = w; } }
    }
}

__device__ __forceinline__ void p3_carry(const Frame& F0, int l) {
    const Frame F = fresh(F0);
    const int gt = F.bid * 512 + F.tid, NGT = F.G * 512;
    for (int e = gt; e < NBATCH * 32768; e += NGT) {
        const int b = e >> 15, r = e & 32767;
        int di; size_t oo;
        if (r < 16384) { di = r >> 6; oo = O_HG_P + (size_t)(l * 8 + b) * 16384 + r; }
        else if (r < 24576) { di = 256 + ((r - 16384) >> 6); oo = O_GLA_P + (size_t)(l * 8 + b) * 8192 + (r - 16384); }
        else { di = 384 + ((r - 24576) >> 6); oo = O_RET_P + (size_t)(l * 8 + b) * 8192 + (r - 24576); }
        float* sp = P_SLOC + (size_t)b * NCH * 32768 + r; const float* dp = P_DEC + (size_t)b * NCH * 512 + di;
        float S = 0.f;
        for (int c0 = 0; c0 < NCH; c0 += 8) {
            float hv[8], dv[8];
#pragma unroll
            for (int c = 0; c < 8; ++c) { hv[c] = sp[(size_t)(c0 + c) * 32768]; dv[c] = dp[(size_t)(c0 + c) * 512]; }
#pragma unroll
            for (int c = 0; c < 8; ++c) { sp[(size_t)(c0 + c) * 32768] = S; S = dv[c] * S + hv[c]; }
        }
        OUTP[oo] = S;
    }
    for (int e = gt; e < NBATCH * 1024; e += NGT) {
        const int b = e >> 10, gp = e & 1023;
        const f32x4 av = *(const f32x4*)(P_S5A + (size_t)(l * 1024 + gp) * 4); const float a64r = av[2], a64i = av[3];
        float* sp = P_S5LOC + (size_t)b * NCH * 2048 + 2 * gp;
        float sr = 0.f, si = 0.f;
        for (int c = 0; c < NCH; ++c) { const f32x2 hv = *(const f32x2*)(sp + (size_t)c * 2048); *(f32x2*)(sp + (size_t)c * 2048) = (f32x2){sr, si};
            const float nr = a64r * sr - a64i * si + hv[0], ni = a64r * si + a64i * sr + hv[1]; sr = nr; si = ni; }
        OUTP[O_S5RE_P + (size_t)(l * 8 + b) * 1024 + gp] = sr; OUTP[O_S5IM_P + (size_t)(l * 8 + b) * 1024 + gp] = si;
    }
}

template <int BR>
__device__ __forceinline__ void samp_att_item(const Frame& F0, int l, int sb, int h) {
    const Frame F = fresh(F0);
    constexpr int DK = (BR == 0) ? 64 : 32, KPS = DK / 8;
    constexpr int QOFF = BR == 0 ? C_HGQ : (BR == 1 ? C_GLQ : C_RTQ), KOFF = BR == 0 ? C_HGF : (BR == 1 ? C_GLK : C_RTK), VOFF = BR == 0 ? C_HGI : (BR == 1 ? C_GLV : C_RTV), ZOFF = BR == 0 ? C_HGZ : (BR == 1 ? C_GLZ : C_RTZ);
    LAS float* QS = (LAS float*)(F.lds + 0);
    LAS float* KSV = (LAS float*)(F.lds + 256);
    LAS float* EG = (LAS float*)(F.lds + 512);
    LAS float* VS = (LAS float*)(F.lds + 768);
    LAS float* PART = (LAS float*)(F.lds + 1024);
    const int tid = F.tid;
    const bf16* pr = P_PROJ + (size_t)(TP + sb) * NPROJ;
    bsync();
    if (tid < DK) {
        const int c = tid;
        if (BR == 0) { const float x = bf2f((short)pr[KOFF + h * 64 + c]), lb = P_LB[l * 256 + h * 64 + c], sg = 1.0f / (1.0f + expf(-x));
            EG[c] = lb + (1.0f - lb) * sg; KSV[c] = (1.0f - lb) / (1.0f + expf(x)); QS[c] = bf2f((short)pr[QOFF + h * 64 + c]); }
        else if (BR == 1) { const float* lrp = P_LR + (size_t)(TP + sb) * 16; float pre = INP(I_GLB)[l * 128 + h * 32 + c];
            for (int r = 0; r < 16; ++r) pre += lrp[r] * INP(I_GLWUP)[(size_t)l * 16 * 128 + r * 128 + h * 32 + c];
            EG[c] = expf(logsigmoidf_(pre) * (1.0f / 16.0f)); QS[c] = bf2f((short)pr[QOFF + h * 32 + c]) * 0.17677669529663687f; KSV[c] = bf2f((short)pr[KOFF + h * 32 + c]); }
        else { const int j = c & 15; const float cs = P_ROT[2048 * 16 + j], sn = P_ROT[2049 * 16 + 2048 * 16 + j];
            const float q1 = bf2f((short)pr[QOFF + h * 32 + j]), q2 = bf2f((short)pr[QOFF + h * 32 + 16 + j]), k1 = bf2f((short)pr[KOFF + h * 32 + j]), k2 = bf2f((short)pr[KOFF + h * 32 + 16 + j]);
            QS[c] = c < 16 ? q1 * cs - q2 * sn : q1 * sn + q2 * cs; KSV[c] = (c < 16 ? k1 * cs - k2 * sn : k1 * sn + k2 * cs) * 0.17677669529663687f;
            EG[c] = 1.0f - exp2f(-5.0f - (float)h); }
    }
    if (tid >= 64 && tid < 128) VS[tid - 64] = bf2f((short)pr[VOFF + h * 64 + (tid - 64)]);
    bsync();
    const int v = tid & 63, ksl = tid >> 6;
    const size_t sbase = ((size_t)(l * NS + sb) * 4 + h) * DK * 64;
    const float* s0 = INP(BR == 0 ? I_SHG : (BR == 1 ? I_SGLA : I_SRET)) + sbase;
    float* s1 = OUTP + (BR == 0 ? O_HG_S : (BR == 1 ? O_GLA_S : O_RET_S)) + sbase;
    float acc = 0.f; const float vvv = VS[v];
#pragma unroll
    for (int kk = 0; kk < KPS; ++kk) { const int k = ksl * KPS + kk; const float sn = EG[k] * s0[k * 64 + v] + KSV[k] * vvv; s1[k * 64 + v] = sn; acc += QS[k] * sn; }
    PART[ksl * 64 + v] = acc;
    bsync();
    if (tid < 64) {
        float o = 0.f;
#pragma unroll
        for (int s = 0; s < 8; ++s) o += PART[s * 64 + tid];
        if (BR == 2) o -= wave_sum(o) * (1.0f / 64.0f);
        const float rstd = 1.0f / sqrtf(wave_sum(o * o) * (1.0f / 64.0f) + EPS);
        const float nw = INP(BR == 0 ? I_HGNW : (BR == 1 ? I_GLNW : I_RTNW))[l * 256 + h * 64 + tid];
        const float z = bf2f((short)pr[ZOFF + h * 64 + tid]);
        P_MIX[(size_t)(TP + sb) * 1024 + 256 * (BR + 1) + h * 64 + tid] = (bf16)f2bf(o * rstd * nw * siluf_(z));
    }
}
__device__ __forceinline__ void samp_s5_item(const Frame& F0, int l, int sb) {
    const Frame F = fresh(F0);
    LAS float* US = (LAS float*)(F.lds + 0);
    LAS float* SS = (LAS float*)(F.lds + 1024);
    LAS float* YS = (LAS float*)(F.lds + 1024 + 8192);
    const int tid = F.tid;
    const bf16* pr = P_PROJ + (size_t)(TP + sb) * NPROJ;
    bsync();
    if (tid < 256) US[tid] = bf2f((short)pr[C_S5U + tid]);
    bsync();
    for (int idx = tid; idx < 1024; idx += 512) { const int g = idx >> 6, p = idx & 63;
        const bf16* bb = P_BBT + (size_t)(l * 16 + g) * 128 * 16; float br = 0.f, bi = 0.f;
#pragma unroll
        for (int c = 0; c < 16; ++c) { const float u = US[16 * g + c]; br += bf2f((short)bb[p * 16 + c]) * u; bi += bf2f((short)bb[(64 + p) * 16 + c]) * u; }
        const f32x4 av = *(const f32x4*)(P_S5A + (size_t)(l * 1024 + idx) * 4);
        const size_t si = (size_t)(l * NS + sb) * 1024 + idx;
        const float s0r = INP(I_S5RE)[si], s0i = INP(I_S5IM)[si];
        const float nr = av[0] * s0r - av[1] * s0i + br, ni = av[0] * s0i + av[1] * s0r + bi;
        OUTP[O_S5RE_S + si] = nr; OUTP[O_S5IM_S + si] = ni; SS[g * 128 + p] = nr; SS[g * 128 + 64 + p] = ni; }
    bsync();
    if (tid < 256) { const int g = tid >> 4, c = tid & 15; const bf16* cc = P_CCN + (size_t)(l * 16 + g) * 16 * 128 + c * 128; float y = 0.f;
        for (int n = 0; n < 128; ++n) y += bf2f((short)cc[n]) * SS[g * 128 + n];
        YS[tid] = gelu_tanh(y + INP(I_S5D)[l * 256 + tid] * US[tid]); }
    bsync();
    if (tid < 256) { const bf16* wg = P_WGLU + (size_t)l * 256 * 256 + (size_t)tid * 256; float gl = 0.f;
        for (int c8 = 0; c8 < 32; ++c8) { const bf16x8 w = *(const bf16x8*)(wg + 8 * c8);
#pragma unroll
            for (int j = 0; j < 8; ++j) gl += bf2f(w[j]) * YS[8 * c8 + j]; }
        const float z = bf2f((short)pr[C_S5Z + tid]);
        P_MIX[(size_t)(TP + sb) * 1024 + tid] = (bf16)f2bf(YS[tid] * sigmoidf_(gl) * siluf_(z)); }
}

__device__ __forceinline__ void final_norm(const Frame& F0) {
    const Frame F = fresh(F0);
    const int gw = F.bid * NWAVES + F.wave, NGW = F.G * NWAVES, lane = F.lane;
    for (int m = gw; m < TT; m += NGW) {
        float* row = m < TP ? OUTP + O_YP + (size_t)m * DM : OUTP + O_YS + (size_t)(m - TP) * DM;
        f32x4* xr = (f32x4*)row + lane; f32x4 v[4]; float s = 0.f;
#pragma unroll
        for (int j = 0; j < 4; ++j) { v[j] = xr[64 * j]; s += (v[j][0] * v[j][0] + v[j][1] * v[j][1]) + (v[j][2] * v[j][2] + v[j][3] * v[j][3]); }
        const float rstd = 1.0f / sqrtf(wave_sum(s) * (1.0f / 1024.0f) + EPS);
        const f32x4* wr = (const f32x4*)INP(I_FNORMW) + lane;
#pragma unroll
        for (int j = 0; j < 4; ++j) xr[64 * j] = v[j] * rstd * wr[64 * j];
    }
}

__global__ void __launch_bounds__(NWAVES * 64, 2) __attribute__((target("no-packed-fp32-ops"))) mk_fwd(Args args) {
    extern __shared__ __attribute__((aligned(16))) unsigned char lds[];
    Frame F;
    F.lds = (LAS unsigned char*)lds;
    F.tid = threadIdx.x; F.lane = F.tid & 63; F.wave = __builtin_amdgcn_readfirstlane(F.tid >> 6); F.G = gridDim.x; F.bid = blockIdx.x; F.kp = (KargPtr)__builtin_amdgcn_kernarg_segment_ptr();
    unsigned char* ws = args.ws;
    volatile LAS unsigned* MISC = (volatile LAS unsigned*)(F.lds + MISC_OFF);
    for (int u = F.tid; u < (LDS_BYTES - LDSCTL_OFF) / 4; u += NWAVES * 64) ((LAS unsigned*)(F.lds + LDSCTL_OFF))[u] = 0u;
    bsync();
    unsigned* barw = (unsigned*)(ws + WS_CTL) + CW_BAR;
    XcdBarrier bar; bar.bar = barw; bar.x = 0; bar.st = nullptr;
    if (N_LAUNCHES == 1) bar = xcd_barrier_post(barw, MISC + 8);
    const int lo = args.ph_lo, hi = args.ph_hi;
#define IN(k) (lo <= (k) && (k) < hi)
#define SEAM(k) do { if (IN(k) && IN((k) + 1)) xcd_barrier(bar); } while (0)

    if (IN(0)) { p0_prologue(F, 7); if ((DUP_MASK) >> 7) p0_prologue(F, (DUP_MASK) >> 7); }
    SEAM(0);
#pragma unroll 1
    for (int l = 0; l < 2; ++l) {
        const int pb = 1 + 5 * l;
        if (IN(pb)) {
            pg8::Gemm g{P_XB, P_WIN + (size_t)l * NPROJ * 1024, TP, NPROJ, DM}; pg8::StaticOrder S; S.init(TP, NPROJ, F.G, F.bid);
            pg8::EpiProj E{P_PROJ, P_ROWSS};
            for (int rep = 0; rep < NREP(1); ++rep) pg8::gemm_phase<pg8::EpiProj, pg8::StaticOrder, true, true>(F.lds, g, S, E);
            for (int rep = 0; rep < NREP(5); ++rep) for (int u = F.bid; u < N_G1_SMALL; u += F.G) g1_small_unit(F, l, u);
        }
        SEAM(pb);
        if (IN(pb + 1)) {
            for (int rep = 0; rep < NREP(2); ++rep)
            for (int it = F.bid; it < NBC; it += F.G) { const int b = it / NCH, ch = it % NCH;
#pragma unroll 1
                for (int h = 0; h < 4; ++h) att_item<0, 2>(F, l, b, ch, h);
#pragma unroll 1
                for (int h = 0; h < 4; ++h) att_item<1, 2>(F, l, b, ch, h);
#pragma unroll 1
                for (int h = 0; h < 4; ++h) att_item<2, 2>(F, l, b, ch, h);
                s5_item<2>(F, l, b, ch); }
        }
        SEAM(pb + 1);
        if (IN(pb + 2)) p3_carry(F, l);
        SEAM(pb + 2);
        if (IN(pb + 3)) {
            for (int rep = 0; rep < NREP(3); ++rep)
            for (int it = F.bid; it < NBC; it += F.G) { const int b = it / NCH, ch = it % NCH;
#pragma unroll 1
                for (int h = 0; h < 4; ++h) att_item<0, 4>(F, l, b, ch, h);
#pragma unroll 1
                for (int h = 0; h < 4; ++h) att_item<1, 4>(F, l, b, ch, h);
#pragma unroll 1
                for (int h = 0; h < 4; ++h) att_item<2, 4>(F, l, b, ch, h);
                s5_item<4>(F, l, b, ch); }
            for (int rep = 0; rep < NREP(6); ++rep)
            for (int it = F.bid; it < NS * 13; it += F.G) { const int sb = it / 13, sub = it % 13;
                if (sub < 4) samp_att_item<0>(F, l, sb, sub); else if (sub < 8) samp_att_item<1>(F, l, sb, sub - 4); else if (sub < 12) samp_att_item<2>(F, l, sb, sub - 8); else samp_s5_item(F, l, sb); }
        }
        SEAM(pb + 3);
        if (IN(pb + 4)) {
            pg8::Gemm g{P_MIX, P_WOUT + (size_t)l * 1024 * 1024, TP, DM, DM}; pg8::StaticOrder S; S.init(TP, DM, F.G, F.bid);
            pg8::EpiRes E{l == 0 ? INP(I_XP) : OUTP + O_YP, OUTP + O_YP, l == 0 ? P_XB : nullptr, P_ROWSS};
            for (int rep = 0; rep < (l == 0 ? NREP(4) : 1); ++rep) pg8::gemm_phase<pg8::EpiRes, pg8::StaticOrder, false, true>(F.lds, g, S, E);
            for (int u = F.bid; u < 32; u += F.G) g2_small_unit(F, l, u);
        }
        SEAM(pb + 4);
    }
    if (IN(11)) final_norm(F);
#undef IN
#undef SEAM
}

extern "C" void kernel_launch(void* const* d_in, const int* in_sizes, int n_in, void* d_out, int out_size, void* d_ws, size_t ws_size, hipStream_t stream) {
    static int grid = 0;
    if (grid == 0) {
        if (n_in != N_INPUTS || in_sizes[0] != TP * DM || (size_t)out_size != O_END || ws_size < WS_END) { fprintf(stderr, "kernel_launch: unexpected shapes (n_in %d, in0 %d, out %d, ws %zu)\n", n_in, n_in > 0 ? in_sizes[0] : -1, out_size, ws_size); grid = -1; return; }
        int dev = 0, cus = 0, per_cu = 0;
        if (hipGetDevice(&dev) != hipSuccess || hipDeviceGetAttribute(&cus, hipDeviceAttributeMultiprocessorCount, dev) != hipSuccess) { grid = -1; return; }
        if (hipFuncSetAttribute((const void*)mk_fwd, hipFuncAttributeMaxDynamicSharedMemorySize, LDS_BYTES) != hipSuccess) { fprintf(stderr, "kernel_launch: hipFuncSetAttribute failed\n"); grid = -1; return; }
        if (hipOccupancyMaxActiveBlocksPerMultiprocessor(&per_cu, (const void*)mk_fwd, NWAVES * 64, LDS_BYTES) != hipSuccess || per_cu < 1) fprintf(stderr, "kernel_launch: occupancy query says %d\n", per_cu);
        (void)hipGetLastError();
        grid = cus < 256 ? cus : 256;
    }
    if (grid < 0) return;
    if (hipMemsetAsync((char*)d_ws + WS_CTL, 0, CTL_ZERO_BYTES, stream) != hipSuccess) return;
    Args a{};
    for (int i = 0; i < N_INPUTS; ++i) a.in[i] = (const float*)d_in[i];
    a.out = (float*)d_out; a.ws = (unsigned char*)d_ws;
    for (int li = 0; li < N_LAUNCHES; ++li) {
        a.ph_lo = (N_LAUNCHES == 1) ? 0 : li; a.ph_hi = (N_LAUNCHES == 1) ? N_PHASES : li + 1; a.li = li;
        hipLaunchKernelGGL(mk_fwd, dim3(grid), dim3(NWAVES * 64), LDS_BYTES, stream, a);
    }
}
```

Before: 1.172 ms.

## Fuse GLA gate projection into low-rank unit and restructure chunk attention prologue

New measurement: 962.0 us. -17.9%, faster.

```diff
diff --git a/kernel.hip b/kernel.hip
--- a/kernel.hip
+++ b/kernel.hip
@@ -185,15 +185,15 @@
 constexpr size_t WS_XB = 20 * MiB;
 constexpr size_t WS_ROWSS = 53 * MiB;
 constexpr size_t WS_ROWSS_S = WS_ROWSS + (size_t)TP * 16 * 4;
-constexpr size_t WS_LR = 55 * MiB;
+constexpr size_t WS_GG = 224 * MiB;
 constexpr size_t WS_PROJ = 57 * MiB;
 constexpr size_t WS_MIX = 154 * MiB;
 constexpr size_t WS_SLOC = 187 * MiB;
 constexpr size_t WS_DEC = 219 * MiB;
 constexpr size_t WS_S5LOC = 220 * MiB;
-constexpr size_t WS_END = 224 * MiB;
-static_assert(WS_ROT + 2 * 2048 * 16 * 4 + 256 <= WS_XB && WS_XB + (size_t)TT * DM * 2 <= WS_ROWSS && WS_ROWSS_S + 128 * 32 * 4 <= WS_LR && WS_LR + (size_t)TT * 16 * 4 <= WS_PROJ, "ws map");
-static_assert(WS_PROJ + (size_t)TT * NPROJ * 2 <= WS_MIX && WS_MIX + (size_t)TT * DM * 2 <= WS_SLOC && WS_SLOC + (size_t)NBC * 32768 * 4 <= WS_DEC && WS_DEC + (size_t)NBC * 512 * 4 <= WS_S5LOC && WS_S5LOC + (size_t)NBC * 2048 * 4 <= WS_END, "ws map");
+constexpr size_t WS_END = 233 * MiB;
+static_assert(WS_ROT + 2 * 2048 * 16 * 4 + 256 <= WS_XB && WS_XB + (size_t)TT * DM * 2 <= WS_ROWSS && WS_ROWSS_S + 128 * 32 * 4 <= WS_PROJ, "ws map");
+static_assert(WS_PROJ + (size_t)TT * NPROJ * 2 <= WS_MIX && WS_MIX + (size_t)TT * DM * 2 <= WS_SLOC && WS_SLOC + (size_t)NBC * 32768 * 4 <= WS_DEC && WS_DEC + (size_t)NBC * 512 * 4 <= WS_S5LOC && WS_S5LOC + (size_t)NBC * 2048 * 4 <= WS_GG && WS_GG + (size_t)TT * 128 * 4 <= WS_END, "ws map");
 constexpr int CW_BAR = 4096;
 
 constexpr int RING_BYTES = 131072;
@@ -218,10 +218,11 @@
 __device__ __forceinline__ unsigned pk2(float lo, float hi) { return f2bf(lo) | (f2bf(hi) << 16); }
 __device__ __forceinline__ float bf2f(short b) { return __builtin_bit_cast(float, ((unsigned)(unsigned short)b) << 16); }
 __device__ __forceinline__ u32x4 pack8(const float* v) { u32x4 w; w.x = pk2(v[0], v[1]); w.y = pk2(v[2], v[3]); w.z = pk2(v[4], v[5]); w.w = pk2(v[6], v[7]); return w; }
-__device__ __forceinline__ float sigmoidf_(float x) { return 1.0f / (1.0f + __expf(-x)); }
-__device__ __forceinline__ float siluf_(float x) { return x / (1.0f + __expf(-x)); }
-__device__ __forceinline__ float logsigmoidf_(float x) { return fminf(x, 0.f) - log1pf(__expf(-fabsf(x))); }
-__device__ __forceinline__ float gelu_tanh(float x) { const float u = 0.7978845608028654f * (x + 0.044715f * x * x * x); return 0.5f * x * (1.0f + tanhf(u)); }
+__device__ __forceinline__ float rcpf_(float x) { return __builtin_amdgcn_rcpf(x); }
+__device__ __forceinline__ float sigmoidf_(float x) { return rcpf_(1.0f + __expf(-x)); }
+__device__ __forceinline__ float siluf_(float x) { return x * rcpf_(1.0f + __expf(-x)); }
+__device__ __forceinline__ float logsigmoidf_(float x) { return fminf(x, 0.f) - __logf(1.0f + __expf(-fabsf(x))); }
+__device__ __forceinline__ float gelu_tanh(float x) { const float u = 0.7978845608028654f * (x + 0.044715f * x * x * x); return x * rcpf_(1.0f + __expf(-2.0f * u)); }
 __device__ __forceinline__ float wave_sum(float v) {
 #pragma unroll
     for (int o = 1; o < 64; o <<= 1) v += __shfl_xor(v, o);
@@ -308,7 +309,7 @@
 #define P_ROT ((float*)(WSP + WS_ROT))
 #define P_ROWSS ((float*)(WSP + WS_ROWSS))
 #define P_ROWSS_S ((float*)(WSP + WS_ROWSS_S))
-#define P_LR ((float*)(WSP + WS_LR))
+#define P_GG ((float*)(WSP + WS_GG))
 #define P_SLOC ((float*)(WSP + WS_SLOC))
 #define P_DEC ((float*)(WSP + WS_DEC))
 #define P_S5LOC ((float*)(WSP + WS_S5LOC))
@@ -384,7 +385,7 @@
     const bf16* bp = Bt + (size_t)(lane & 15) * 1024 + 8 * (lane >> 4);
 #pragma unroll
     for (int n = 0; n < NT; ++n) acc[n] = (f32x4){0.f, 0.f, 0.f, 0.f};
-#pragma unroll 4
+#pragma unroll 8
     for (int ks = 0; ks < 32; ++ks) {
         const bf16x8 a = *(const bf16x8*)(ap + 32 * ks);
 #pragma unroll
@@ -481,7 +482,21 @@
         small_unit<1>(P_XB + (size_t)row0 * 1024, P_WLR + (size_t)l * 16 * 1024, wave, lane, acc);
         const int row = row0 + 16 * wave + r;
         const float rs = row < TP ? rstd_prompt(F, row) : rstd_sample(F, row - TP);
-        *(f32x4*)(P_LR + (size_t)row * 16 + 4 * q) = acc[0] * rs;
+        float lrv[16];
+#pragma unroll
+        for (int qq = 0; qq < 4; ++qq)
+#pragma unroll
+            for (int rr = 0; rr < 4; ++rr) lrv[4 * qq + rr] = __shfl(acc[0][rr] * rs, r + 16 * qq);
+        const float* wup = INP(I_GLWUP) + (size_t)l * 16 * 128 + 32 * q; const float* bg = INP(I_GLB) + l * 128 + 32 * q;
+        float* gout = P_GG + (size_t)row * 128 + 32 * q;
+#pragma unroll 2
+        for (int jc = 0; jc < 8; ++jc) { f32x4 a4 = *(const f32x4*)(bg + 4 * jc);
+#pragma unroll
+            for (int rr = 0; rr < 16; ++rr) a4 += *(const f32x4*)(wup + rr * 128 + 4 * jc) * lrv[rr];
+            f32x4 g4;
+#pragma unroll
+            for (int j = 0; j < 4; ++j) g4[j] = logsigmoidf_(a4[j]) * (1.0f / 16.0f);
+            *(f32x4*)(gout + 4 * jc) = g4; }
     } else {
         const int c0 = (u - 129) * 32;
         f32x4 acc[2];
@@ -508,166 +523,186 @@
     if (q == 0) P_ROWSS_S[(size_t)srow * 32 + u] = ss;
 }
 
+__device__ __forceinline__ f32x4 tile16T(const LAS bf16* A, int lda, const LAS bf16* Bt, int ldb, int K, int lane) {
+    const LAS bf16* ap = A + (lane & 15) * lda + 8 * (lane >> 4);
+    const LAS bf16* bp = Bt + (lane & 15) * ldb + 8 * (lane >> 4);
+    f32x4 acc = {0.f, 0.f, 0.f, 0.f};
+    for (int k0 = 0; k0 < K; k0 += 32) {
+        const bf16x8 a = *(const LAS bf16x8*)(ap + k0), b = *(const LAS bf16x8*)(bp + k0);
+        acc = __builtin_amdgcn_mfma_f32_16x16x32_bf16(b, a, acc, 0, 0, 0);
+    }
+    return acc;
+}
 template <int BR, int PH>
 __device__ __forceinline__ void att_item(const Frame& F0, int l, int b, int ch, int h) {
     const Frame F = fresh(F0);
-    constexpr int DK = (BR == 0) ? 64 : 32, NG = DK / 8, KS = DK + 64;
+    constexpr int DK = (BR == 0) ? 64 : 32, NG = DK / 8, KS = DK + 64, NWV = DK / 8, RPW = 64 / NWV;
     constexpr int QOFF = BR == 0 ? C_HGQ : (BR == 1 ? C_GLQ : C_RTQ), KOFF = BR == 0 ? C_HGF : (BR == 1 ? C_GLK : C_RTK), VOFF = BR == 0 ? C_HGI : (BR == 1 ? C_GLV : C_RTV), ZOFF = BR == 0 ? C_HGZ : (BR == 1 ? C_GLZ : C_RTZ);
     constexpr int SOFF = BR == 0 ? 0 : (BR == 1 ? 16384 : 24576), DOFF = BR == 0 ? 0 : (BR == 1 ? 256 : 384);
     LAS unsigned char* L = F.lds;
-    LAS float* GB = (LAS float*)(L + 0);
-    LAS float* SEGT = (LAS float*)(L + 16384);
-    LAS bf16* A1 = (LAS bf16*)(L + 20480);
-    LAS bf16* B1 = (LAS bf16*)(L + 37888);
-    LAS bf16* QH = (LAS bf16*)(L + 55296);
-    LAS bf16* KH = (LAS bf16*)(L + 64512);
-    LAS float* OB = (LAS float*)(L + 55296);
-    LAS bf16* KT = (LAS bf16*)(L + 87552);
-    LAS bf16* VT = (LAS bf16*)(L + 96768);
+    LAS float* WT = (LAS float*)(L + 0);
+    LAS float* PART = (LAS float*)(L + 2048);
+    LAS bf16* A1 = (LAS bf16*)(L + 4096);
+    LAS bf16* B1 = (LAS bf16*)(L + 21504);
+    LAS bf16* QH = (LAS bf16*)(L + 38912);
+    LAS bf16* KH = (LAS bf16*)(L + 48128);
+    LAS bf16* KT = (LAS bf16*)(L + 71168);
+    LAS bf16* VT = (LAS bf16*)(L + 80384);
     const int tid = F.tid, lane = F.lane, wave = F.wave;
     const size_t row0 = (size_t)b * SEQ + (size_t)ch * CH;
     const bf16* proj = P_PROJ;
-    bsync();
     const bool act = tid < 64 * NG;
     const int t = tid / NG, kg = tid % NG;
-    float qv[8], kv[8], gv[8];
+    const int tv = tid >> 3, vg = tid & 7;
+    bf16x8 q8 = {}, k8 = {}, qp8 = {}, kp8 = {}; f32x4 g0 = {}, g1 = {}, rc0 = {}, rc1 = {}, rs0 = {}, rs1 = {}, lb0 = {}, lb1 = {};
     if (act) {
         const bf16* pr = proj + (row0 + t) * NPROJ;
-        if (BR == 0) {
-            const bf16x8 qq = *(const bf16x8*)(pr + QOFF + h * 64 + 8 * kg), ff = *(const bf16x8*)(pr + KOFF + h * 64 + 8 * kg);
-            const float* lbp = P_LB + l * 256 + h * 64 + 8 * kg;
-#pragma unroll
-            for (int j = 0; j < 8; ++j) { const float x = bf2f(ff[j]), lb = lbp[j], sg = 1.0f / (1.0f + expf(-x)), f = lb + (1.0f - lb) * sg;
-                gv[j] = fmaxf(logf(f), -60.f); kv[j] = (1.0f - lb) / (1.0f + expf(x)); qv[j] = bf2f(qq[j]); }
-        } else if (BR == 1) {
-            const bf16x8 qq = *(const bf16x8*)(pr + QOFF + h * 32 + 8 * kg), kk = *(const bf16x8*)(pr + KOFF + h * 32 + 8 * kg);
-            const f32x4* lrp = (const f32x4*)(P_LR + (row0 + t) * 16);
-            const f32x4 l0 = lrp[0], l1 = lrp[1], l2 = lrp[2], l3 = lrp[3];
-            const float lrv[16] = {l0[0], l0[1], l0[2], l0[3], l1[0], l1[1], l1[2], l1[3], l2[0], l2[1], l2[2], l2[3], l3[0], l3[1], l3[2], l3[3]};
-            const float* wup = INP(I_GLWUP) + (size_t)l * 16 * 128 + h * 32 + 8 * kg; const float* bg = INP(I_GLB) + l * 128 + h * 32 + 8 * kg;
-            float pre[8];
-#pragma unroll
-            for (int j = 0; j < 8; ++j) pre[j] = bg[j];
-#pragma unroll
-            for (int r = 0; r < 16; ++r) { const f32x4 w0 = *(const f32x4*)(wup + r * 128), w1 = *(const f32x4*)(wup + r * 128 + 4);
-#pragma unroll
-                for (int j = 0; j < 4; ++j) { pre[j] += lrv[r] * w0[j]; pre[4 + j] += lrv[r] * w1[j]; } }
-#pragma unroll
-            for (int j = 0; j < 8; ++j) { gv[j] = logsigmoidf_(pre[j]) * (1.0f / 16.0f); qv[j] = bf2f(qq[j]) * 0.17677669529663687f; kv[j] = bf2f(kk[j]); }
-        } else {
-            const bf16x8 qo = *(const bf16x8*)(pr + QOFF + h * 32 + 8 * kg), qp = *(const bf16x8*)(pr + QOFF + h * 32 + 8 * (kg ^ 2));
-            const bf16x8 ko = *(const bf16x8*)(pr + KOFF + h * 32 + 8 * kg), kp = *(const bf16x8*)(pr + KOFF + h * 32 + 8 * (kg ^ 2));
-            const int pos = ch * CH + t;
-            const float* rc = P_ROT + (size_t)pos * 16 + 8 * (kg & 1); const float* rsn = P_ROT + 2049 * 16 + (size_t)pos * 16 + 8 * (kg & 1);
-            const float lg = log1pf(-exp2f(-5.0f - (float)h));
-#pragma unroll
-            for (int j = 0; j < 8; ++j) { const float c = rc[j], s = rsn[j], a = bf2f(qo[j]), pq = bf2f(qp[j]), bk = bf2f(ko[j]), pk = bf2f(kp[j]);
-                qv[j] = kg < 2 ? a * c - pq * s : pq * s + a * c;
-                kv[j] = (kg < 2 ? bk * c - pk * s : pk * s + bk * c) * 0.17677669529663687f; gv[j] = lg; }
-        }
-        *(f32x4*)(GB + t * DK + 8 * kg) = (f32x4){gv[0], gv[1], gv[2], gv[3]}; *(f32x4*)(GB + t * DK + 8 * kg + 4) = (f32x4){gv[4], gv[5], gv[6], gv[7]};
-    }
-    bsync();
-    {
-        constexpr int RPS = DK / 8;
-        const int k = tid % DK, seg = tid / DK; float s = 0.f;
-#pragma unroll
-        for (int r = 0; r < RPS; ++r) { const int idx = (seg * RPS + r) * DK + k; s += GB[idx]; GB[idx] = s; }
-        SEGT[seg * DK + k] = s;
-        bsync();
-        float pre = 0.f;
-        for (int s2 = 0; s2 < seg; ++s2) pre += SEGT[s2 * DK + k];
-#pragma unroll
-        for (int r = 0; r < RPS; ++r) { const int idx = (seg * RPS + r) * DK + k; GB[idx] += pre; }
-    }
-    bsync();
-    const int tv = tid >> 3, vg = tid & 7;
+        q8 = *(const bf16x8*)(pr + QOFF + h * DK + 8 * kg); k8 = *(const bf16x8*)(pr + KOFF + h * DK + 8 * kg);
+        if (BR == 0) { const f32x4* lbp = (const f32x4*)(P_LB + l * 256 + h * 64 + 8 * kg); lb0 = lbp[0]; lb1 = lbp[1]; }
+        if (BR == 1) { const f32x4* gp = (const f32x4*)(P_GG + (row0 + t) * 128 + h * 32 + 8 * kg); g0 = gp[0]; g1 = gp[1]; }
+        if (BR == 2) { qp8 = *(const bf16x8*)(pr + QOFF + h * 32 + 8 * (kg ^ 2)); kp8 = *(const bf16x8*)(pr + KOFF + h * 32 + 8 * (kg ^ 2));
+            const int pos = ch * CH + t; const f32x4* rc = (const f32x4*)(P_ROT + (size_t)pos * 16 + 8 * (kg & 1)); const f32x4* rsn = (const f32x4*)(P_ROT + 2049 * 16 + (size_t)pos * 16 + 8 * (kg & 1));
+            rc0 = rc[0]; rc1 = rc[1]; rs0 = rsn[0]; rs1 = rsn[1]; }
+    }
     const bf16x8 vv = *(const bf16x8*)(proj + (row0 + tv) * NPROJ + VOFF + h * 64 + 8 * vg);
     float* sl = P_SLOC + ((size_t)(b * NCH + ch) * 32768 + SOFF + (size_t)h * DK * 64);
+    constexpr int NSP = DK * 64 / 4 / 512;
+    f32x4 sp4[NSP] = {};
+    const int ti = wave >> 1, vj0 = 2 * (wave & 1), fr = lane & 15, fq = lane >> 4;
+    bf16x4 z4[2] = {}; f32x4 nw4[2] = {};
+    if (PH == 4) {
+#pragma unroll
+        for (int n = 0; n < NSP; ++n) sp4[n] = *(const f32x4*)(sl + 4 * (tid + 512 * n));
+        const float* nw = INP(BR == 0 ? I_HGNW : (BR == 1 ? I_GLNW : I_RTNW)) + l * 256 + h * 64;
+#pragma unroll
+        for (int e = 0; e < 2; ++e) { z4[e] = *(const bf16x4*)(proj + (row0 + 16 * ti + fr) * NPROJ + ZOFF + h * 64 + 16 * (vj0 + e) + 4 * fq); nw4[e] = *(const f32x4*)(nw + 16 * (vj0 + e) + 4 * fq); }
+    }
+    float qv[8], kv[8], bt[8];
+    if (act) {
+        if (BR == 0) { const float lbv[8] = {lb0[0], lb0[1], lb0[2], lb0[3], lb1[0], lb1[1], lb1[2], lb1[3]};
+#pragma unroll
+            for (int j = 0; j < 8; ++j) { const float x = bf2f(k8[j]), lb = lbv[j], e = __expf(-x), sg = rcpf_(1.0f + e), f = lb + (1.0f - lb) * sg;
+                bt[j] = fmaxf(__logf(f), -60.f); kv[j] = (1.0f - lb) * e * sg; qv[j] = bf2f(q8[j]); }
+        } else if (BR == 1) { const float gg[8] = {g0[0], g0[1], g0[2], g0[3], g1[0], g1[1], g1[2], g1[3]};
+#pragma unroll
+            for (int j = 0; j < 8; ++j) { bt[j] = gg[j]; qv[j] = bf2f(q8[j]) * 0.17677669529663687f; kv[j] = bf2f(k8[j]); }
+        } else { const float cs[8] = {rc0[0], rc0[1], rc0[2], rc0[3], rc1[0], rc1[1], rc1[2], rc1[3]}, sn[8] = {rs0[0], rs0[1], rs0[2], rs0[3], rs1[0], rs1[1], rs1[2], rs1[3]};
+            const float lg = __logf(1.0f - exp2f(-5.0f - (float)h));
+#pragma unroll
+            for (int j = 0; j < 8; ++j) { const float a = bf2f(q8[j]), pq = bf2f(qp8[j]), bk = bf2f(k8[j]), pk = bf2f(kp8[j]);
+                qv[j] = kg < 2 ? a * cs[j] - pq * sn[j] : pq * sn[j] + a * cs[j];
+                kv[j] = (kg < 2 ? bk * cs[j] - pk * sn[j] : pk * sn[j] + bk * cs[j]) * 0.17677669529663687f; bt[j] = lg; }
+        }
+        const int tl = lane / NG;
+#pragma unroll
+        for (int d = 1; d < RPW; d <<= 1) {
+#pragma unroll
+            for (int j = 0; j < 8; ++j) { const float up = __shfl_up(bt[j], d * NG); if (tl >= d) bt[j] += up; } }
+    }
+    bsync();
+    if (act && (lane / NG) == RPW - 1) { *(LAS f32x4*)(WT + wave * 64 + 8 * kg) = (f32x4){bt[0], bt[1], bt[2], bt[3]}; *(LAS f32x4*)(WT + wave * 64 + 8 * kg + 4) = (f32x4){bt[4], bt[5], bt[6], bt[7]}; }
+    bsync();
+    float Bv[4][8], bl[8];
+    if (act) {
+        float run[8];
+#pragma unroll
+        for (int j = 0; j < 8; ++j) { run[j] = 0.f; Bv[0][j] = 0.f; }
+        float own[8];
+#pragma unroll
+        for (int j = 0; j < 8; ++j) own[j] = 0.f;
+#pragma unroll
+        for (int w2 = 0; w2 < NWV; ++w2) {
+            if (w2 == wave) {
+#pragma unroll
+                for (int j = 0; j < 8; ++j) own[j] = run[j]; }
+            if (w2 * RPW == 16) {
+#pragma unroll
+                for (int j = 0; j < 8; ++j) Bv[1][j] = run[j]; }
+            if (w2 * RPW == 32) {
+#pragma unroll
+                for (int j = 0; j < 8; ++j) Bv[2][j] = run[j]; }
+            if (w2 * RPW == 48) {
+#pragma unroll
+                for (int j = 0; j < 8; ++j) Bv[3][j] = run[j]; }
+            const f32x4 w0 = *(const LAS f32x4*)(WT + w2 * 64 + 8 * kg), w1 = *(const LAS f32x4*)(WT + w2 * 64 + 8 * kg + 4);
+            run[0] += w0[0]; run[1] += w0[1]; run[2] += w0[2]; run[3] += w0[3]; run[4] += w1[0]; run[5] += w1[1]; run[6] += w1[2]; run[7] += w1[3];
+        }
+#pragma unroll
+        for (int j = 0; j < 8; ++j) { bl[j] = run[j]; bt[j] += own[j]; }
+    }
     if (PH == 2) {
         if (act) {
-            const f32x4 b0 = *(const LAS f32x4*)(GB + t * DK + 8 * kg), b1 = *(const LAS f32x4*)(GB + t * DK + 8 * kg + 4);
-            const f32x4 e0 = *(const LAS f32x4*)(GB + 63 * DK + 8 * kg), e1 = *(const LAS f32x4*)(GB + 63 * DK + 8 * kg + 4);
-            const float bt[8] = {b0[0], b0[1], b0[2], b0[3], b1[0], b1[1], b1[2], b1[3]}, bl[8] = {e0[0], e0[1], e0[2], e0[3], e1[0], e1[1], e1[2], e1[3]};
-#pragma unroll
-            for (int j = 0; j < 8; ++j) KT[(8 * kg + j) * 72 + t] = (bf16)f2bf(kv[j] * expf(bl[j] - bt[j]));
+#pragma unroll
+            for (int j = 0; j < 8; ++j) KT[(8 * kg + j) * 72 + t] = (bf16)f2bf(kv[j] * __expf(bl[j] - bt[j]));
+            if (t == 63) { float* dp = P_DEC + (size_t)(b * NCH + ch) * 512 + DOFF + h * DK + 8 * kg;
+                *(f32x4*)dp = (f32x4){__expf(bl[0]), __expf(bl[1]), __expf(bl[2]), __expf(bl[3])}; *(f32x4*)(dp + 4) = (f32x4){__expf(bl[4]), __expf(bl[5]), __expf(bl[6]), __expf(bl[7])}; }
         }
 #pragma unroll
         for (int j = 0; j < 8; ++j) VT[(8 * vg + j) * 72 + tv] = (bf16)vv[j];
-        if (tid < DK) P_DEC[(size_t)(b * NCH + ch) * 512 + DOFF + h * DK + tid] = expf(GB[63 * DK + tid]);
         bsync();
         constexpr int NTL = (DK / 16) * 4;
         for (int T = wave; T < NTL; T += 8) { const int ki = T >> 2, vj = T & 3;
             const f32x4 d = tile16(KT + 16 * ki * 72, 72, VT + 16 * vj * 72, 72, 64, lane);
 #pragma unroll
-            for (int r = 0; r < 4; ++r) sl[(16 * ki + 4 * (lane >> 4) + r) * 64 + 16 * vj + (lane & 15)] = d[r]; }
+            for (int r = 0; r < 4; ++r) sl[(16 * ki + 4 * fq + r) * 64 + 16 * vj + fr] = d[r]; }
     } else {
         if (act) {
-            const f32x4 b0 = *(const LAS f32x4*)(GB + t * DK + 8 * kg), b1 = *(const LAS f32x4*)(GB + t * DK + 8 * kg + 4);
-            const float bt[8] = {b0[0], b0[1], b0[2], b0[3], b1[0], b1[1], b1[2], b1[3]};
             const int it = t >> 4; float o8[8];
 #pragma unroll
-            for (int j = 0; j < 8; ++j) o8[j] = qv[j] * expf(bt[j]);
+            for (int j = 0; j < 8; ++j) o8[j] = qv[j] * __expf(bt[j]);
             *(LAS u32x4*)(A1 + t * 136 + 8 * kg) = pack8(o8);
 #pragma unroll
             for (int i = 0; i < 4; ++i) {
                 if (i >= it) {
-                    float br[8];
-                    if (i == 0) {
-#pragma unroll
-                        for (int j = 0; j < 8; ++j) br[j] = 0.f;
-                    } else { const f32x4 r0 = *(const LAS f32x4*)(GB + (16 * i - 1) * DK + 8 * kg), r1 = *(const LAS f32x4*)(GB + (16 * i - 1) * DK + 8 * kg + 4);
-                        br[0] = r0[0]; br[1] = r0[1]; br[2] = r0[2]; br[3] = r0[3]; br[4] = r1[0]; br[5] = r1[1]; br[6] = r1[2]; br[7] = r1[3]; }
                     if (i == it) {
 #pragma unroll
-                        for (int j = 0; j < 8; ++j) o8[j] = qv[j] * expf(bt[j] - br[j]);
+                        for (int j = 0; j < 8; ++j) o8[j] = qv[j] * __expf(bt[j] - Bv[i][j]);
                         *(LAS u32x4*)(QH + t * 72 + 8 * kg) = pack8(o8);
                     }
 #pragma unroll
-                    for (int j = 0; j < 8; ++j) o8[j] = kv[j] * expf(fminf(br[j] - bt[j], 80.f));
+                    for (int j = 0; j < 8; ++j) o8[j] = kv[j] * __expf(fminf(Bv[i][j] - bt[j], 80.f));
                     *(LAS u32x4*)(KH + (8 * i * (i + 1) + t) * 72 + 8 * kg) = pack8(o8);
                 }
             }
         }
 #pragma unroll
         for (int j = 0; j < 8; ++j) B1[(8 * vg + j) * 136 + DK + tv] = (bf16)vv[j];
-        for (int idx = tid; idx < DK * 64; idx += 512) { const int k = idx >> 6, v = idx & 63; B1[v * 136 + k] = (bf16)f2bf(sl[idx]); }
+#pragma unroll
+        for (int n = 0; n < NSP; ++n) { const int idx = 4 * (tid + 512 * n), k = idx >> 6, v = idx & 63;
+#pragma unroll
+            for (int j = 0; j < 4; ++j) B1[(v + j) * 136 + k] = (bf16)f2bf(sp4[n][j]); }
         bsync();
 #pragma unroll
         for (int e = 0; e < 2; ++e) { const int T = 2 * wave + e, i = T >> 2, j = T & 3;
             f32x4 d = {0.f, 0.f, 0.f, 0.f};
             if (j <= i) d = tile16(QH + 16 * i * 72, 72, KH + (8 * i * (i + 1) + 16 * j) * 72, 72, DK, lane);
 #pragma unroll
-            for (int r = 0; r < 4; ++r) { const int tt = 4 * (lane >> 4) + r, ss = lane & 15; const float val = (j < i || (j == i && ss <= tt)) ? d[r] : 0.f;
-                A1[(16 * i + tt) * 136 + DK + 16 * j + ss] = (bf16)f2bf(val); } }
+            for (int r = 0; r < 4; ++r) { const int tt = 4 * fq + r; const float val = (j < i || (j == i && fr <= tt)) ? d[r] : 0.f;
+                A1[(16 * i + tt) * 136 + DK + 16 * j + fr] = (bf16)f2bf(val); } }
         bsync();
-#pragma unroll
-        for (int e = 0; e < 2; ++e) { const int T = 2 * wave + e, ti = T >> 2, vj = T & 3;
-            const f32x4 d = tile16(A1 + 16 * ti * 136, 136, B1 + 16 * vj * 136, 136, KS, lane);
-#pragma unroll
-            for (int r = 0; r < 4; ++r) OB[(16 * ti + 4 * (lane >> 4) + r) * 68 + 16 * vj + (lane & 15)] = d[r]; }
+        f32x4 o[2];
+#pragma unroll
+        for (int e = 0; e < 2; ++e) o[e] = tile16T(A1 + 16 * ti * 136, 136, B1 + 16 * (vj0 + e) * 136, 136, KS, lane);
+        float s1 = 0.f, s2 = 0.f;
+#pragma unroll
+        for (int e = 0; e < 2; ++e)
+#pragma unroll
+            for (int r = 0; r < 4; ++r) { s1 += o[e][r]; s2 += o[e][r] * o[e][r]; }
+        s1 += __shfl_xor(s1, 16); s1 += __shfl_xor(s1, 32); s2 += __shfl_xor(s2, 16); s2 += __shfl_xor(s2, 32);
+        if (fq == 0) *(LAS f32x2*)(PART + ((16 * ti + fr) * 2 + (wave & 1)) * 2) = (f32x2){s1, s2};
         bsync();
         {
-            const int tr = tid >> 3, sg = tid & 7;
-            const f32x4 o0 = *(const LAS f32x4*)(OB + tr * 68 + 8 * sg), o1 = *(const LAS f32x4*)(OB + tr * 68 + 8 * sg + 4);
-            float o[8] = {o0[0], o0[1], o0[2], o0[3], o1[0], o1[1], o1[2], o1[3]};
-            if (BR == 2) { float s = 0.f;
-#pragma unroll
-                for (int j = 0; j < 8; ++j) s += o[j];
-                s += __shfl_xor(s, 1); s += __shfl_xor(s, 2); s += __shfl_xor(s, 4);
-                const float mean = s * (1.0f / 64.0f);
-#pragma unroll
-                for (int j = 0; j < 8; ++j) o[j] -= mean; }
-            float ss = 0.f;
-#pragma unroll
-            for (int j = 0; j < 8; ++j) ss += o[j] * o[j];
-            ss += __shfl_xor(ss, 1); ss += __shfl_xor(ss, 2); ss += __shfl_xor(ss, 4);
-            const float rstd = 1.0f / sqrtf(ss * (1.0f / 64.0f) + EPS);
-            const float* nw = INP(BR == 0 ? I_HGNW : (BR == 1 ? I_GLNW : I_RTNW)) + l * 256 + h * 64 + 8 * sg;
-            const bf16x8 zz = *(const bf16x8*)(proj + (row0 + tr) * NPROJ + ZOFF + h * 64 + 8 * sg);
-#pragma unroll
-            for (int j = 0; j < 8; ++j) o[j] = o[j] * rstd * nw[j] * siluf_(bf2f(zz[j]));
-            *(u32x4*)(P_MIX + (row0 + tr) * 1024 + 256 * (BR + 1) + h * 64 + 8 * sg) = pack8(o);
+            const f32x4 pp = *(const LAS f32x4*)(PART + (16 * ti + fr) * 4);
+            const float S = pp[0] + pp[2], SS = pp[1] + pp[3];
+            float mean = 0.f, var = SS * (1.0f / 64.0f);
+            if (BR == 2) { mean = S * (1.0f / 64.0f); var -= mean * mean; }
+            const float rstd = rsqrtf(fmaxf(var, 0.f) + EPS);
+#pragma unroll
+            for (int e = 0; e < 2; ++e) { float y[4];
+#pragma unroll
+                for (int r = 0; r < 4; ++r) y[r] = (o[e][r] - mean) * rstd * nw4[e][r] * siluf_(bf2f(z4[e][r]));
+                u32x2 w; w.x = pk2(y[0], y[1]); w.y = pk2(y[2], y[3]);
+                *(u32x2*)(P_MIX + (row0 + 16 * ti + fr) * 1024 + 256 * (BR + 1) + h * 64 + 16 * (vj0 + e) + 4 * fq) = w; }
         }
     }
 }
@@ -708,11 +743,15 @@
             float* s5l = P_S5LOC + ((size_t)(b * NCH + ch) * 16 + g) * 128 + 2 * lane;
             float sr = 0.f, si = 0.f;
             if (PH == 4) { const f32x2 s0 = *(const f32x2*)s5l; sr = s0[0]; si = s0[1]; }
-            for (int t = 0; t < 64; ++t) {
-                const int i0 = s5idx(t, lane), i1 = s5idx(t, 64 + lane);
-                const float br = bf2f((short)SR[i0]), bi = bf2f((short)SR[i1]);
-                const float nr = ar * sr - ai * si + br, ni = ar * si + ai * sr + bi; sr = nr; si = ni;
-                if (PH == 4) { SR[i0] = (bf16)f2bf(sr); SR[i1] = (bf16)f2bf(si); }
+            for (int t0 = 0; t0 < 64; t0 += 8) {
+                float brv[8], biv[8];
+#pragma unroll
+                for (int u = 0; u < 8; ++u) { brv[u] = bf2f((short)SR[s5idx(t0 + u, lane)]); biv[u] = bf2f((short)SR[s5idx(t0 + u, 64 + lane)]); }
+#pragma unroll
+                for (int u = 0; u < 8; ++u) { const float nr = __builtin_fmaf(ar, sr, __builtin_fmaf(-ai, si, brv[u])), ni = __builtin_fmaf(ar, si, __builtin_fmaf(ai, sr, biv[u])); sr = nr; si = ni; brv[u] = nr; biv[u] = ni; }
+                if (PH == 4) {
+#pragma unroll
+                    for (int u = 0; u < 8; ++u) { SR[s5idx(t0 + u, lane)] = (bf16)f2bf(brv[u]); SR[s5idx(t0 + u, 64 + lane)] = (bf16)f2bf(biv[u]); } }
             }
             if (PH == 2) *(f32x2*)s5l = (f32x2){sr, si};
         }
@@ -783,12 +822,12 @@
         else { di = 384 + ((r - 24576) >> 6); oo = O_RET_P + (size_t)(l * 8 + b) * 8192 + (r - 24576); }
         float* sp = P_SLOC + (size_t)b * NCH * 32768 + r; const float* dp = P_DEC + (size_t)b * NCH * 512 + di;
         float S = 0.f;
-        for (int c0 = 0; c0 < NCH; c0 += 8) {
-            float hv[8], dv[8];
-#pragma unroll
-            for (int c = 0; c < 8; ++c) { hv[c] = sp[(size_t)(c0 + c) * 32768]; dv[c] = dp[(size_t)(c0 + c) * 512]; }
-#pragma unroll
-            for (int c = 0; c < 8; ++c) { sp[(size_t)(c0 + c) * 32768] = S; S = dv[c] * S + hv[c]; }
+        for (int c0 = 0; c0 < NCH; c0 += 16) {
+            float hv[16], dv[16];
+#pragma unroll
+            for (int c = 0; c < 16; ++c) { hv[c] = sp[(size_t)(c0 + c) * 32768]; dv[c] = dp[(size_t)(c0 + c) * 512]; }
+#pragma unroll
+            for (int c = 0; c < 16; ++c) { sp[(size_t)(c0 + c) * 32768] = S; S = dv[c] * S + hv[c]; }
         }
         OUTP[oo] = S;
     }
@@ -818,11 +857,9 @@
     bsync();
     if (tid < DK) {
         const int c = tid;
-        if (BR == 0) { const float x = bf2f((short)pr[KOFF + h * 64 + c]), lb = P_LB[l * 256 + h * 64 + c], sg = 1.0f / (1.0f + expf(-x));
-            EG[c] = lb + (1.0f - lb) * sg; KSV[c] = (1.0f - lb) / (1.0f + expf(x)); QS[c] = bf2f((short)pr[QOFF + h * 64 + c]); }
-        else if (BR == 1) { const float* lrp = P_LR + (size_t)(TP + sb) * 16; float pre = INP(I_GLB)[l * 128 + h * 32 + c];
-            for (int r = 0; r < 16; ++r) pre += lrp[r] * INP(I_GLWUP)[(size_t)l * 16 * 128 + r * 128 + h * 32 + c];
-            EG[c] = expf(logsigmoidf_(pre) * (1.0f / 16.0f)); QS[c] = bf2f((short)pr[QOFF + h * 32 + c]) * 0.17677669529663687f; KSV[c] = bf2f((short)pr[KOFF + h * 32 + c]); }
+        if (BR == 0) { const float x = bf2f((short)pr[KOFF + h * 64 + c]), lb = P_LB[l * 256 + h * 64 + c], e = __expf(-x), sg = rcpf_(1.0f + e);
+            EG[c] = lb + (1.0f - lb) * sg; KSV[c] = (1.0f - lb) * e * sg; QS[c] = bf2f((short)pr[QOFF + h * 64 + c]); }
+        else if (BR == 1) { EG[c] = __expf(P_GG[(size_t)(TP + sb) * 128 + h * 32 + c]); QS[c] = bf2f((short)pr[QOFF + h * 32 + c]) * 0.17677669529663687f; KSV[c] = bf2f((short)pr[KOFF + h * 32 + c]); }
         else { const int j = c & 15; const float cs = P_ROT[2048 * 16 + j], sn = P_ROT[2049 * 16 + 2048 * 16 + j];
             const float q1 = bf2f((short)pr[QOFF + h * 32 + j]), q2 = bf2f((short)pr[QOFF + h * 32 + 16 + j]), k1 = bf2f((short)pr[KOFF + h * 32 + j]), k2 = bf2f((short)pr[KOFF + h * 32 + 16 + j]);
             QS[c] = c < 16 ? q1 * cs - q2 * sn : q1 * sn + q2 * cs; KSV[c] = (c < 16 ? k1 * cs - k2 * sn : k1 * sn + k2 * cs) * 0.17677669529663687f;
```
